# Kernel optimization log

Measured on AMD Instinct MI355X. Metric: run time of the kernel, lower is better.

The kernel has to match this reference:

```python
"""One inference step (DEPTH layers) of a hybrid decoder with parallel head groups:
RetNet multi-scale retention (chunkwise-recurrent form) || causal Conformer convolution
module, merged by one output projection, sandwich RMSNorm, dense SwiGLU FFN, and 16
Hymba-style meta tokens prepended to prompt sequences.

Inputs:
  x_prompt   (BATCH, SEQ, D_MODEL)              new prompt sequences (tokens at positions 16..SEQ+15)
  x_sample   (DEC_BATCH, DEC_SEQ, D_MODEL)      new tokens of running sequences (positions PAST_LEN..)
  state_ret  (DEPTH, DEC_BATCH, RET_HEADS, RET_HEAD_DIM, RET_HEAD_DIM)  retention recurrent state
  state_conv (DEPTH, DEC_BATCH, CONV_WIDTH-1, CONV_CH)                 last 30 GLU outputs (conv input rows)
  weights (see setup_inputs)
Returns the tuple
  (y_prompt      (BATCH, SEQ, D_MODEL),
   y_sample      (DEC_BATCH, DEC_SEQ, D_MODEL),
   ret_prompt    (DEPTH, BATCH, RET_HEADS, RET_HEAD_DIM, RET_HEAD_DIM),
   conv_prompt   (DEPTH, BATCH, CONV_WIDTH-1, CONV_CH),
   ret_sample    (DEPTH, DEC_BATCH, RET_HEADS, RET_HEAD_DIM, RET_HEAD_DIM),
   conv_sample   (DEPTH, DEC_BATCH, CONV_WIDTH-1, CONV_CH))
"""
import jax, jax.numpy as jnp
from jax import lax

D_MODEL = 1024
BATCH = 8
SEQ = 2048
DEPTH = 1
DEC_BATCH = 128
DEC_SEQ = 1
PAST_LEN = 16384

N_META = 16
RET_HEADS = 4
RET_HEAD_DIM = 128
RET_W = RET_HEADS * RET_HEAD_DIM
CONV_CH = D_MODEL - RET_W
CONV_WIDTH = 31
CHUNK = 128
ROPE_BASE = 10000.0
D_FF = ((8 * D_MODEL // 3 + 255) // 256) * 256
IN_COLS = 4 * RET_W + 2 * CONV_CH
EPS = 1e-6


def rms_norm(x, w):
    x32 = x.astype(jnp.float32)
    y = x32 * lax.rsqrt(jnp.mean(x32 * x32, axis=-1, keepdims=True) + EPS)
    return (y * w.astype(jnp.float32)).astype(x.dtype)


def log_gammas():
    return jnp.log(1.0 - 2.0 ** (-5.0 - jnp.arange(RET_HEADS, dtype=jnp.float32)))


def rotary(x, pos):
    half = RET_HEAD_DIM // 2
    inv = 1.0 / (ROPE_BASE ** jnp.linspace(0.0, 1.0, half, dtype=jnp.float32))
    ang = pos.astype(jnp.float32)[:, None] * inv[None, :]
    cos = jnp.cos(ang)[None, :, None, :]
    sin = jnp.sin(ang)[None, :, None, :]
    x1, x2 = x[..., :half], x[..., half:]
    return jnp.concatenate([x1 * cos - x2 * sin, x1 * sin + x2 * cos], axis=-1)


def retention_chunkwise(q, k, v):
    """q,k,v: (B, L, H, Dh) f32 with L = SEQ + N_META. The meta tokens form a leading
    partial chunk (front-padded with zero q/k/v rows), real tokens fill CHUNK-sized chunks.
    Exactly equal to the per-token recurrence S_t = g S_{t-1} + k_t^T v_t, o_t = q_t S_t."""
    B, L, H, Dh = q.shape
    pad = CHUNK - N_META
    padf = lambda t: jnp.pad(t, ((0, 0), (pad, 0), (0, 0), (0, 0)))
    Lp = L + pad
    nc = Lp // CHUNK
    qc = padf(q).reshape(B, nc, CHUNK, H, Dh)
    kc = padf(k).reshape(B, nc, CHUNK, H, Dh)
    vc = padf(v).reshape(B, nc, CHUNK, H, Dh)
    lg = log_gammas()
    idx = jnp.arange(CHUNK, dtype=jnp.float32)
    diff = idx[:, None] - idx[None, :]
    mask = jnp.where(diff[None] >= 0, jnp.exp(lg[:, None, None] * jnp.maximum(diff, 0.0)[None]), 0.0)
    dec_end = jnp.exp(lg[:, None] * (CHUNK - 1 - idx)[None, :])
    dec_start = jnp.exp(lg[:, None] * (idx + 1.0)[None, :])
    chunk_dec = jnp.exp(lg * CHUNK)
    scores = jnp.einsum('bnihd,bnjhd->bnhij', qc, kc) * mask[None, None]
    o_intra = jnp.einsum('bnhij,bnjhe->bnihe', scores, vc)
    kv = jnp.einsum('bnjhd,bnjhe->bnhde', kc * dec_end.T[None, None, :, :, None], vc)

    def step(R, kv_n):
        return chunk_dec[None, :, None, None] * R + kv_n, R

    R_final, R_prev = lax.scan(step, jnp.zeros((B, H, Dh, Dh), jnp.float32), jnp.moveaxis(kv, 1, 0))
    R_prev = jnp.moveaxis(R_prev, 0, 1)
    o_inter = jnp.einsum('bnihd,bnhde->bnihe', qc, R_prev) * dec_start.T[None, None, :, :, None]
    o = (o_intra + o_inter).reshape(B, Lp, H, Dh)[:, pad:]
    return o, R_final


def retention_recurrent(q, k, v, S0):
    """Per-token recurrence over the new tokens. q,k,v: (B, T, H, Dh) f32; S0: (B, H, Dh, Dh)."""
    g = jnp.exp(log_gammas())[None, :, None, None]

    def step(S, qkv):
        q_t, k_t, v_t = qkv
        S = g * S + jnp.einsum('bhd,bhe->bhde', k_t, v_t)
        return S, jnp.einsum('bhd,bhde->bhe', q_t, S)

    S, o = lax.scan(step, S0, (jnp.moveaxis(q, 1, 0), jnp.moveaxis(k, 1, 0), jnp.moveaxis(v, 1, 0)))
    return jnp.moveaxis(o, 0, 1), S


def conformer_conv(a, b, buf, conv_w, conv_b, ln_g, ln_b):
    """GLU -> causal depthwise conv (width 31, left context from buf) -> LayerNorm over channels -> swish.
    The final pointwise projection is the conv group's rows of the shared output projection."""
    u = a * jax.nn.sigmoid(b)
    cat = jnp.concatenate([buf.astype(u.dtype), u], axis=1)
    y = lax.conv_general_dilated(cat, conv_w[:, None, :].astype(u.dtype), window_strides=(1,),
                                 padding='VALID', dimension_numbers=('NWC', 'WIO', 'NWC'),
                                 feature_group_count=CONV_CH) + conv_b
    new_buf = cat[:, -(CONV_WIDTH - 1):]
    y32 = y.astype(jnp.float32)
    mu = jnp.mean(y32, axis=-1, keepdims=True)
    var = jnp.mean(jnp.square(y32 - mu), axis=-1, keepdims=True)
    yn = (y32 - mu) * lax.rsqrt(var + EPS) * ln_g.astype(jnp.float32) + ln_b.astype(jnp.float32)
    return jax.nn.silu(yn).astype(a.dtype), new_buf


def layer(h, pos, ret_state, conv_buf, n_mix_pre, n_mix_post, n_ffn_pre, n_ffn_post,
          w_in, conv_w, conv_b, ln_g, ln_b, w_out, w_ffn_in, w_ffn_out):
    B, T, _ = h.shape
    xn = rms_norm(h, n_mix_pre)
    proj = xn @ w_in
    q, k, v, g, a, b = jnp.split(proj, [RET_W, 2 * RET_W, 3 * RET_W, 4 * RET_W, 4 * RET_W + CONV_CH], axis=-1)
    heads = lambda t: t.astype(jnp.float32).reshape(B, T, RET_HEADS, RET_HEAD_DIM)
    qh = rotary(heads(q), pos)
    kh = rotary(heads(k), pos) * (RET_HEAD_DIM ** -0.5)
    vh = heads(v)
    if ret_state is None:
        o, new_ret = retention_chunkwise(qh, kh, vh)
    else:
        o, new_ret = retention_recurrent(qh, kh, vh, ret_state.astype(jnp.float32))
    o = o * lax.rsqrt(jnp.mean(o * o, axis=-1, keepdims=True) + EPS)
    ret_out = (o.reshape(B, T, RET_W) * jax.nn.silu(g.astype(jnp.float32))).astype(h.dtype)
    conv_out, new_buf = conformer_conv(a, b, conv_buf, conv_w, conv_b, ln_g, ln_b)
    mix = jnp.concatenate([ret_out, conv_out], axis=-1) @ w_out
    h = h + rms_norm(mix, n_mix_post)
    xf = rms_norm(h, n_ffn_pre)
    gate, up = jnp.split(xf @ w_ffn_in, [D_FF], axis=-1)
    h = h + rms_norm((jax.nn.silu(gate) * up) @ w_ffn_out, n_ffn_post)
    return h, new_ret, new_buf


def setup_inputs(seed: int = 0) -> dict:
    key = jax.random.key(seed)
    ks = jax.random.split(key, 20)
    f32 = jnp.float32
    nrm = lambda k, shape, s: jax.random.normal(k, shape, f32) * s
    gain = lambda k: 1.0 + nrm(k, (DEPTH, D_MODEL), 0.05)
    return {
        "x_prompt": nrm(ks[0], (BATCH, SEQ, D_MODEL), 1.0),
        "x_sample": nrm(ks[1], (DEC_BATCH, DEC_SEQ, D_MODEL), 1.0),
        "state_ret": nrm(ks[2], (DEPTH, DEC_BATCH, RET_HEADS, RET_HEAD_DIM, RET_HEAD_DIM), 0.1),
        "state_conv": nrm(ks[3], (DEPTH, DEC_BATCH, CONV_WIDTH - 1, CONV_CH), 0.5),
        "meta_tokens": nrm(ks[4], (N_META, D_MODEL), 1.0),
        "norm_mix_pre": gain(ks[5]),
        "norm_mix_post": gain(ks[6]),
        "norm_ffn_pre": gain(ks[7]),
        "norm_ffn_post": gain(ks[8]),
        "w_in": nrm(ks[9], (DEPTH, D_MODEL, IN_COLS), D_MODEL ** -0.5),
        "conv_w": nrm(ks[10], (DEPTH, CONV_WIDTH, CONV_CH), CONV_WIDTH ** -0.5),
        "conv_b": nrm(ks[11], (DEPTH, CONV_CH), 0.02),
        "conv_ln_g": 1.0 + nrm(ks[12], (DEPTH, CONV_CH), 0.05),
        "conv_ln_b": nrm(ks[13], (DEPTH, CONV_CH), 0.02),
        "w_out": nrm(ks[14], (DEPTH, RET_W + CONV_CH, D_MODEL), (RET_W + CONV_CH) ** -0.5),
        "w_ffn_in": nrm(ks[15], (DEPTH, D_MODEL, 2 * D_FF), D_MODEL ** -0.5),
        "w_ffn_out": nrm(ks[16], (DEPTH, D_FF, D_MODEL), D_FF ** -0.5),
    }


def reference(x_prompt, x_sample, state_ret, state_conv, meta_tokens, norm_mix_pre, norm_mix_post,
              norm_ffn_pre, norm_ffn_post, w_in, conv_w, conv_b, conv_ln_g, conv_ln_b, w_out,
              w_ffn_in, w_ffn_out):
    B = x_prompt.shape[0]
    meta = jnp.broadcast_to(meta_tokens.astype(x_prompt.dtype)[None], (B, N_META, D_MODEL))
    hp = jnp.concatenate([meta, x_prompt], axis=1)
    pos_p = jnp.arange(SEQ + N_META)
    hs = x_sample
    pos_s = PAST_LEN + jnp.arange(x_sample.shape[1])
    ret_p_list, conv_p_list, ret_s_list, conv_s_list = [], [], [], []
    for l in range(DEPTH):
        lw = (norm_mix_pre[l], norm_mix_post[l], norm_ffn_pre[l], norm_ffn_post[l], w_in[l], conv_w[l],
              conv_b[l], conv_ln_g[l], conv_ln_b[l], w_out[l], w_ffn_in[l], w_ffn_out[l])
        zero_buf = jnp.zeros((B, CONV_WIDTH - 1, CONV_CH), hp.dtype)
        hp, r_p, c_p = layer(hp, pos_p, None, zero_buf, *lw)
        hs, r_s, c_s = layer(hs, pos_s, state_ret[l], state_conv[l], *lw)
        ret_p_list.append(r_p); conv_p_list.append(c_p)
        ret_s_list.append(r_s); conv_s_list.append(c_s)
    y_prompt = hp[:, N_META:]
    y_sample = hs
    ret_prompt = jnp.stack(ret_p_list)
    conv_prompt = jnp.stack(conv_p_list)
    ret_sample = jnp.stack(ret_s_list)
    conv_sample = jnp.stack(conv_s_list)
    return (y_prompt, y_sample, ret_prompt, conv_prompt, ret_sample, conv_sample)
```

## Files before the change

kernel.hip:

```cpp
#include <hip/hip_runtime.h>
#include <hip/hip_cooperative_groups.h>
#include <cstdio>
#include <cstdint>
namespace cg = cooperative_groups;

#define LAS __attribute__((address_space(3)))
typedef unsigned short bf16_t;
typedef short bf16x8 __attribute__((ext_vector_type(8)));
typedef short s16x4 __attribute__((ext_vector_type(4)));
typedef float f32x4 __attribute__((ext_vector_type(4)));
typedef float f32x2 __attribute__((ext_vector_type(2)));
typedef unsigned u32x4 __attribute__((ext_vector_type(4)));
typedef unsigned u32x2 __attribute__((ext_vector_type(2)));

constexpr int D = 1024, NB = 8, SEQ = 2048, NS = 128, NMETA = 16, NH = 4, HD = 128, RW = 512, CC = 512, CW = 31, FF = 2816, INC = 3072;
constexpr int ROW_S = NB * SEQ;
constexpr int ROW_M = ROW_S + NS;
constexpr int ROW_E = ROW_M + NMETA;
constexpr int MP = 16640;
constexpr float EPS = 1e-6f;
constexpr size_t OFF_YS = (size_t)ROW_S * D, OFF_RETP = OFF_YS + (size_t)NS * D, OFF_CONVP = OFF_RETP + (size_t)NB * NH * HD * HD,
                 OFF_RETS = OFF_CONVP + (size_t)NB * 30 * CC, OFF_CONVS = OFF_RETS + (size_t)NS * NH * HD * HD;
constexpr size_t KiB = 1024, MiB = 1u << 20;
constexpr size_t WS_ROPE = 0;
constexpr size_t WS_CTL = MiB + 512 * KiB, CTL_BYTES = 16384;
constexpr size_t WS_W1T = 2 * MiB, WS_WOT = 8 * MiB, WS_W3T = 10 * MiB, WS_W4T = 21 * MiB;
constexpr size_t WS_XN = 26 * MiB + 512 * KiB;
constexpr size_t SZ_QS = (size_t)MP * 512 * 2;
constexpr size_t WS_Q = 59 * MiB, WS_K = WS_Q + SZ_QS, WS_V = WS_K + SZ_QS, WS_SG = WS_V + SZ_QS, WS_U = WS_SG + SZ_QS;
constexpr size_t WS_MIXIN = WS_U + SZ_QS;
constexpr size_t WS_KV = WS_MIXIN + (size_t)MP * 1024 * 2;
constexpr size_t WS_RP = WS_KV + (size_t)516 * 65536;
constexpr size_t WS_MIX = WS_RP + (size_t)512 * 32768;
constexpr size_t WS_ACT = WS_Q;
constexpr size_t WS_FFN = WS_KV;
constexpr size_t WS_END = WS_MIX + (size_t)MP * 1024 * 2;
static_assert(WS_END <= 256 * MiB, "ws");
static_assert(WS_ACT + (size_t)MP * FF * 2 <= WS_KV, "act overlay");
static_assert(WS_FFN + (size_t)MP * 1024 * 2 <= WS_MIX, "ffn overlay");
constexpr int LDS_BYTES = 147456;

__device__ __forceinline__ unsigned cvt_pk_bf16(float lo, float hi) { unsigned r; asm volatile("v_cvt_pk_bf16_f32 %0, %1, %2" : "=v"(r) : "v"(lo), "v"(hi)); return r; }
__device__ __forceinline__ float bf2f(unsigned short b) { return __uint_as_float(((unsigned)b) << 16); }
__device__ __forceinline__ float bflo(unsigned w) { return __uint_as_float(w << 16); }
__device__ __forceinline__ float bfhi(unsigned w) { return __uint_as_float(w & 0xffff0000u); }
__device__ __forceinline__ float wave_sum(float v) {
#pragma unroll
    for (int o = 1; o < 64; o <<= 1) v += __shfl_xor(v, o);
    return v;
}
__device__ __forceinline__ float silu_f(float x) { return x / (1.0f + __expf(-x)); }
__device__ __forceinline__ float lg2gamma(int h) { return log2f(1.0f - exp2f(-5.0f - (float)h)); }

namespace pg8 {
constexpr int BM = 256, BK = 64, HALF = 128, HTB = HALF * BK * 2, STAGE_BYTES = 8 * HTB, NXCD = 8, WGM = 8;
__device__ __forceinline__ int lds_byte(int r, int c) { const int st = (r >> 4) * 2 + (c >> 5), rr = r & 15, cc = c & 31, ob = rr * 64 + cc * 2; return st * 1024 + (ob ^ (((ob >> 9) & 1) << 5)); }
__device__ __forceinline__ void stage_rc(int b, int& R, int& C) { const int st = b / 1024, sb = b % 1024, swz = sb ^ (((sb >> 9) & 1) << 5); R = (st >> 1) * 16 + swz / 64; C = (st & 1) * 32 + (swz % 64) / 2; }
__device__ __forceinline__ int perm32(int rho) { const int n = rho >> 4, i = rho & 15; return 8 * (i >> 2) + 4 * n + (i & 3); }
struct Unit { int pm, pn; };
struct Gemm { const bf16_t* A; const bf16_t* Bt; int M, N, K; };
struct StaticOrder {
    int nM, nN, nwg, G, c;
    __device__ void init(int M, int N, int G_, int c_) { nM = M / BM; nN = N / BM; nwg = nM * nN; G = G_; c = c_; }
    __device__ bool next(int i, Unit& u) const {
        const long L = (long)i * G + c; if (L >= nwg) return false;
        int wgid = (int)L; { const int q = nwg / NXCD, r = nwg % NXCD, xcd = wgid % NXCD, off = wgid / NXCD; wgid = (xcd < r ? xcd * (q + 1) : r * (q + 1) + (xcd - r) * q) + off; }
        const int nig = WGM * nN, gid = wgid / nig, fm = gid * WGM, gsz = (nM - fm) < WGM ? (nM - fm) : WGM;
        u.pm = fm + ((wgid % nig) % gsz); u.pn = (wgid % nig) / gsz; return true;
    }
};

template <class Epi>
__device__ __forceinline__ void gemm_phase(LAS unsigned char* lds, const Gemm g, const StaticOrder& S, const Epi& E) {
    int tid_ = threadIdx.x; asm volatile("" : "+v"(tid_));
    const int tid = tid_, wid = __builtin_amdgcn_readfirstlane(tid >> 6), lane = tid & 63, wr = wid >> 2, wc = wid & 3, fr = lane & 15, fq = lane >> 4;
    const int K = g.K, nt = K / BK;
    unsigned voffA[2], voffB[2];
#pragma unroll
    for (int i = 0; i < 2; ++i) { int R, C; stage_rc(tid * 16 + i * 8192, R, C); const int Rb = ((R & ~31) + perm32(R & 31));
        voffA[i] = (unsigned)(R * K + C) * 2u; voffB[i] = (unsigned)(Rb * K + C) * 2u; }
    const size_t kstep = (size_t)(BK * 2);
    const size_t hstep = (size_t)HALF * K * 2;
    const size_t tstep = 2 * hstep;
    const unsigned ldsw = (unsigned)wid * 1024u;
    const int aoff = lds_byte(wr * 64 + fr, fq * 8), boff = lds_byte(wc * 32 + fr, fq * 8);
#define PG8_SA(b, h) (((b) * 2 + (h)) * HTB)
#define PG8_SB(b, h) ((4 + (b) * 2 + (h)) * HTB)
#define PG8_STAGE(bufoff, gbase, voff) do { _Pragma("unroll") for (int _i = 0; _i < 2; ++_i) \
        __builtin_amdgcn_global_load_lds((const unsigned*)((const char*)(gbase) + (voff)[_i]), (LAS unsigned*)(lds + (bufoff) + ldsw + _i * 8192), 16, 0, 0); } while (0)
#define PG8_LDA(dst, b, h) do { _Pragma("unroll") for (int m = 0; m < 4; ++m) _Pragma("unroll") for (int k = 0; k < 2; ++k) dst[m][k] = *(const LAS bf16x8*)(lds + PG8_SA(b, h) + aoff + m * 2048 + k * 1024); } while (0)
#define PG8_LDB(dst, b, h) do { _Pragma("unroll") for (int n = 0; n < 2; ++n) _Pragma("unroll") for (int k = 0; k < 2; ++k) dst[n][k] = *(const LAS bf16x8*)(lds + PG8_SB(b, h) + boff + n * 2048 + k * 1024); } while (0)
#define PG8_MMA(ai, bj, At, Bt) do { __builtin_amdgcn_s_setprio(1); _Pragma("unroll") for (int m = 0; m < 4; ++m) _Pragma("unroll") for (int n = 0; n < 2; ++n) _Pragma("unroll") for (int k = 0; k < 2; ++k) \
        acc[ai][bj][m][n] = __builtin_amdgcn_mfma_f32_16x16x32_bf16(Bt[n][k], At[m][k], acc[ai][bj][m][n], 0, 0, 0); __builtin_amdgcn_s_setprio(0); } while (0)
#define PG8_WAIT_V(n) asm volatile("s_waitcnt vmcnt(" #n ")" ::: "memory")
#define PG8_WAIT_L(n) asm volatile("s_waitcnt lgkmcnt(" #n ")" ::: "memory")
#define PG8_BAR __builtin_amdgcn_s_barrier()
#define PG8_SCHED __builtin_amdgcn_sched_barrier(0)
    Unit cur, nxt; int ui = 0;
    if (!S.next(0, cur)) return;
    f32x4 acc[2][2][4][2];
#pragma unroll
    for (int a = 0; a < 2; ++a)
#pragma unroll
        for (int b = 0; b < 2; ++b)
#pragma unroll
            for (int m = 0; m < 4; ++m)
#pragma unroll
                for (int n = 0; n < 2; ++n) acc[a][b][m][n] = (f32x4){0.f, 0.f, 0.f, 0.f};
    bf16x8 At[4][2], B0[2][2], B1[2][2];
    const char* cA = (const char*)g.A + (size_t)cur.pm * tstep; const char* cB = (const char*)g.Bt + (size_t)cur.pn * tstep;
    PG8_STAGE(PG8_SB(0, 0), cB, voffB); PG8_STAGE(PG8_SB(0, 1), cB + hstep, voffB); PG8_STAGE(PG8_SA(0, 0), cA, voffA); PG8_STAGE(PG8_SA(0, 1), cA + hstep, voffA);
    if (wr == 1) PG8_BAR;
    PG8_WAIT_V(2); PG8_BAR;
    PG8_STAGE(PG8_SB(1, 0), cB + kstep, voffB); PG8_STAGE(PG8_SA(1, 0), cA + kstep, voffA); PG8_STAGE(PG8_SB(1, 1), cB + hstep + kstep, voffB);
    PG8_WAIT_V(6); PG8_BAR;
    for (;;) {
        const bool has_next = S.next(ui + 1, nxt);
        const char* nA = has_next ? (const char*)g.A + (size_t)nxt.pm * tstep : cA; const char* nB = has_next ? (const char*)g.Bt + (size_t)nxt.pn * tstep : cB;
        for (int t = 0; t < nt; t += 2) {
            const bool last = (t == nt - 2);
            const char* a1 = cA + (size_t)(t + 1) * kstep;
            const char* a2 = last ? nA : cA + (size_t)(t + 2) * kstep; const char* b2 = last ? nB : cB + (size_t)(t + 2) * kstep;
            const char* a3 = a2 + kstep; const char* b3 = b2 + kstep;
            PG8_LDB(B0, 0, 0); PG8_LDB(B1, 0, 1); PG8_SCHED; PG8_LDA(At, 0, 0); PG8_STAGE(PG8_SA(1, 1), a1 + hstep, voffA);
            PG8_WAIT_V(8); PG8_WAIT_L(0); PG8_BAR; PG8_MMA(0, 0, At, B0); PG8_MMA(0, 1, At, B1); PG8_BAR; PG8_SCHED;
            PG8_LDA(At, 0, 1); PG8_STAGE(PG8_SB(0, 0), b2, voffB); PG8_STAGE(PG8_SB(0, 1), b2 + hstep, voffB); PG8_STAGE(PG8_SA(0, 0), a2, voffA);
            PG8_WAIT_V(8); PG8_WAIT_L(0); PG8_BAR; PG8_MMA(1, 0, At, B0); PG8_MMA(1, 1, At, B1); PG8_BAR; PG8_SCHED;
            PG8_LDB(B0, 1, 0); PG8_LDB(B1, 1, 1); PG8_SCHED; PG8_LDA(At, 1, 0); PG8_STAGE(PG8_SA(0, 1), a2 + hstep, voffA);
            PG8_WAIT_V(8); PG8_WAIT_L(0); PG8_BAR; PG8_MMA(0, 0, At, B0); PG8_MMA(0, 1, At, B1); PG8_BAR; PG8_SCHED;
            PG8_LDA(At, 1, 1); PG8_STAGE(PG8_SB(1, 0), b3, voffB); PG8_STAGE(PG8_SB(1, 1), b3 + hstep, voffB); PG8_STAGE(PG8_SA(1, 0), a3, voffA);
            PG8_WAIT_V(8); PG8_WAIT_L(0); PG8_BAR; PG8_MMA(1, 0, At, B0); PG8_MMA(1, 1, At, B1); PG8_BAR; PG8_SCHED;
        }
        if (wr == 0) PG8_BAR;
        E(acc, cur, wr, wc, fr, fq);
        if (!has_next) break;
#pragma unroll
        for (int a = 0; a < 2; ++a)
#pragma unroll
            for (int b = 0; b < 2; ++b)
#pragma unroll
                for (int m = 0; m < 4; ++m)
#pragma unroll
                    for (int n = 0; n < 2; ++n) acc[a][b][m][n] = (f32x4){0.f, 0.f, 0.f, 0.f};
        cur = nxt; cA = nA; cB = nB; ++ui;
        if (wr == 1) PG8_BAR;
    }
    PG8_WAIT_V(0);
    PG8_BAR;
#undef PG8_SA
#undef PG8_SB
#undef PG8_STAGE
#undef PG8_LDA
#undef PG8_LDB
#undef PG8_MMA
#undef PG8_WAIT_V
#undef PG8_WAIT_L
#undef PG8_BAR
#undef PG8_SCHED
}
}

__device__ __forceinline__ u32x4 pack8(const f32x4 a, const f32x4 b) { u32x4 w; w.x = cvt_pk_bf16(a[0], a[1]); w.y = cvt_pk_bf16(a[2], a[3]); w.z = cvt_pk_bf16(b[0], b[1]); w.w = cvt_pk_bf16(b[2], b[3]); return w; }

struct EpiPlain {
    bf16_t* O; int ldc;
    __device__ __forceinline__ void operator()(const f32x4 (&acc)[2][2][4][2], const pg8::Unit& u, int wr, int wc, int fr, int fq) const {
        const int row0 = u.pm * 256 + wr * 64 + fr, col0 = u.pn * 256 + wc * 32 + 8 * fq;
#pragma unroll
        for (int ai = 0; ai < 2; ++ai)
#pragma unroll
            for (int m = 0; m < 4; ++m) { bf16_t* rowp = O + (size_t)(row0 + ai * 128 + m * 16) * ldc + col0;
#pragma unroll
                for (int bj = 0; bj < 2; ++bj) *(u32x4*)(rowp + bj * 128) = pack8(acc[ai][bj][m][0], acc[ai][bj][m][1]); }
    }
};
struct EpiGlu {
    bf16_t* O;
    __device__ __forceinline__ void operator()(const f32x4 (&acc)[2][2][4][2], const pg8::Unit& u, int wr, int wc, int fr, int fq) const {
        const int row0 = u.pm * 256 + wr * 64 + fr, col0 = u.pn * 128 + wc * 32 + 8 * fq;
#pragma unroll
        for (int ai = 0; ai < 2; ++ai)
#pragma unroll
            for (int m = 0; m < 4; ++m) { bf16_t* rowp = O + (size_t)(row0 + ai * 128 + m * 16) * FF + col0;
                f32x4 o0, o1;
#pragma unroll
                for (int j = 0; j < 4; ++j) { o0[j] = silu_f(acc[ai][0][m][0][j]) * acc[ai][1][m][0][j]; o1[j] = silu_f(acc[ai][0][m][1][j]) * acc[ai][1][m][1][j]; }
                *(u32x4*)rowp = pack8(o0, o1); }
    }
};
struct EpiProj {
    bf16_t *Q, *Kb, *V, *SG, *U; const f32x2* rope; float* out;
    __device__ __forceinline__ void operator()(const f32x4 (&acc)[2][2][4][2], const pg8::Unit& u, int wr, int wc, int fr, int fq) const {
        const int pn = u.pn, jj0 = wc * 32 + 8 * fq;
        if (pn < 4) {
            const int sec = pn >> 1, head = (pn & 1) * 2 + (wc >> 1), dlow = (wc & 1) * 32 + 8 * fq;
            const float lg2 = lg2gamma(head);
            bf16_t* dst = sec ? Kb : Q;
#pragma unroll
            for (int ai = 0; ai < 2; ++ai)
#pragma unroll
                for (int m = 0; m < 4; ++m) {
                    const int r = u.pm * 256 + ai * 128 + wr * 64 + m * 16 + fr;
                    int pidx, li;
                    if (r < ROW_S) { pidx = 16 + (r & 2047); li = r & 127; }
                    else if (r < ROW_M) { pidx = 2064; li = 0; }
                    else if (r < ROW_E) { pidx = r - ROW_M; li = 112 + pidx; }
                    else { pidx = 0; li = 0; }
                    const float sc = sec ? 0.08838834764831845f * exp2f(-lg2 * (float)li) : exp2f(lg2 * (float)li);
                    const f32x4* rp = (const f32x4*)(rope + (size_t)pidx * 64 + dlow);
                    const f32x4 cs0 = rp[0], cs1 = rp[1], cs2 = rp[2], cs3 = rp[3];
                    const f32x4 x1a = acc[ai][0][m][0], x1b = acc[ai][0][m][1], x2a = acc[ai][1][m][0], x2b = acc[ai][1][m][1];
                    f32x4 o1a, o1b, o2a, o2b;
                    o1a[0] = (x1a[0] * cs0[0] - x2a[0] * cs0[1]) * sc; o2a[0] = (x1a[0] * cs0[1] + x2a[0] * cs0[0]) * sc;
                    o1a[1] = (x1a[1] * cs0[2] - x2a[1] * cs0[3]) * sc; o2a[1] = (x1a[1] * cs0[3] + x2a[1] * cs0[2]) * sc;
                    o1a[2] = (x1a[2] * cs1[0] - x2a[2] * cs1[1]) * sc; o2a[2] = (x1a[2] * cs1[1] + x2a[2] * cs1[0]) * sc;
                    o1a[3] = (x1a[3] * cs1[2] - x2a[3] * cs1[3]) * sc; o2a[3] = (x1a[3] * cs1[3] + x2a[3] * cs1[2]) * sc;
                    o1b[0] = (x1b[0] * cs2[0] - x2b[0] * cs2[1]) * sc; o2b[0] = (x1b[0] * cs2[1] + x2b[0] * cs2[0]) * sc;
                    o1b[1] = (x1b[1] * cs2[2] - x2b[1] * cs2[3]) * sc; o2b[1] = (x1b[1] * cs2[3] + x2b[1] * cs2[2]) * sc;
                    o1b[2] = (x1b[2] * cs3[0] - x2b[2] * cs3[1]) * sc; o2b[2] = (x1b[2] * cs3[1] + x2b[2] * cs3[0]) * sc;
                    o1b[3] = (x1b[3] * cs3[2] - x2b[3] * cs3[3]) * sc; o2b[3] = (x1b[3] * cs3[3] + x2b[3] * cs3[2]) * sc;
                    bf16_t* rowp = dst + (size_t)r * 512 + head * 128 + dlow;
                    *(u32x4*)rowp = pack8(o1a, o1b);
                    *(u32x4*)(rowp + 64) = pack8(o2a, o2b);
                }
        } else if (pn < 8) {
            bf16_t* dst = pn < 6 ? V : SG; const bool act = pn >= 6;
            const int colt = (pn & 1) * 256 + jj0;
#pragma unroll
            for (int ai = 0; ai < 2; ++ai)
#pragma unroll
                for (int m = 0; m < 4; ++m) {
                    const int r = u.pm * 256 + ai * 128 + wr * 64 + m * 16 + fr;
#pragma unroll
                    for (int bj = 0; bj < 2; ++bj) {
                        f32x4 a = acc[ai][bj][m][0], b = acc[ai][bj][m][1];
                        if (act) {
#pragma unroll
                            for (int j = 0; j < 4; ++j) { a[j] = silu_f(a[j]); b[j] = silu_f(b[j]); } }
                        *(u32x4*)(dst + (size_t)r * 512 + colt + bj * 128) = pack8(a, b); }
                }
        } else {
            const int c0 = (pn - 8) * 128 + jj0;
#pragma unroll
            for (int ai = 0; ai < 2; ++ai)
#pragma unroll
                for (int m = 0; m < 4; ++m) {
                    const int r = u.pm * 256 + ai * 128 + wr * 64 + m * 16 + fr;
                    f32x4 o0, o1;
#pragma unroll
                    for (int j = 0; j < 4; ++j) { o0[j] = acc[ai][0][m][0][j] / (1.0f + __expf(-acc[ai][1][m][0][j])); o1[j] = acc[ai][0][m][1][j] / (1.0f + __expf(-acc[ai][1][m][1][j])); }
                    *(u32x4*)(U + (size_t)r * 512 + c0) = pack8(o0, o1);
                    if (r < ROW_S) { const int s = r & 2047; if (s >= SEQ - 30) { float* p = out + OFF_CONVP + ((size_t)((r >> 11) * 30 + (s - (SEQ - 30))) * 512 + c0); *(f32x4*)p = o0; *(f32x4*)(p + 4) = o1; } }
                    else if (r < ROW_M) { float* p = out + OFF_CONVS + ((size_t)((r - ROW_S) * 30 + 29) * 512 + c0); *(f32x4*)p = o0; *(f32x4*)(p + 4) = o1; }
                }
        }
    }
};

__device__ __forceinline__ int src_w1(int n) {
    const int pn = n >> 8, j = n & 255, bj = j >> 7, jj = j & 127;
    if (pn < 4) { const int sec = pn >> 1, head = (pn & 1) * 2 + (jj >> 6), d = (jj & 63) + 64 * bj; return sec * 512 + head * 128 + d; }
    if (pn < 8) return n;
    return 2048 + 512 * bj + 128 * (pn - 8) + jj;
}
__device__ __forceinline__ int src_w3(int n) { const int pn = n >> 8, j = n & 255, bj = j >> 7, jj = j & 127; return FF * bj + 128 * pn + jj; }
template <int MODE>
__device__ __forceinline__ void p0_transpose_item(const float* W, int K, int N, bf16_t* WT, LAS float* scr, int item, int lane) {
    const int nblk = N / 32, kb = item / nblk, nb = item % nblk, k0 = 64 * kb, n0 = 32 * nb;
    const int s0 = MODE == 1 ? src_w1(n0) : MODE == 2 ? src_w3(n0) : n0;
#pragma unroll 8
    for (int i = 0; i < 32; ++i) { const int kk = 2 * i + (lane >> 5); scr[kk * 33 + (lane & 31)] = W[(size_t)(k0 + kk) * N + s0 + (lane & 31)]; }
    asm volatile("s_waitcnt lgkmcnt(0)" ::: "memory");
    const int c = lane & 7;
#pragma unroll
    for (int j = 0; j < 4; ++j) { const int n = (lane >> 3) + 8 * j; const LAS float* s = scr + (8 * c) * 33 + n;
        u32x4 o; o.x = cvt_pk_bf16(s[0 * 33], s[1 * 33]); o.y = cvt_pk_bf16(s[2 * 33], s[3 * 33]); o.z = cvt_pk_bf16(s[4 * 33], s[5 * 33]); o.w = cvt_pk_bf16(s[6 * 33], s[7 * 33]);
        *(u32x4*)(WT + (size_t)(n0 + n) * K + k0 + 8 * c) = o; }
    asm volatile("s_waitcnt lgkmcnt(0)" ::: "memory");
}
__device__ __forceinline__ void sincos_acc(float angf, float& s, float& c) {
    const double a = (double)angf; const double n = rint(a * 0.15915494309189535);
    double r = fma(-n, 6.283185307179586, a); r = fma(-n, 2.4492935982947064e-16, r);
    const double h = 0.5 * r, h2 = h * h;
    double sp = -1.0 / 1307674368000.0; sp = sp * h2 + 1.0 / 6227020800.0; sp = sp * h2 - 1.0 / 39916800.0; sp = sp * h2 + 1.0 / 362880.0; sp = sp * h2 - 1.0 / 5040.0; sp = sp * h2 + 1.0 / 120.0; sp = sp * h2 - 1.0 / 6.0; sp = sp * h2 + 1.0;
    const double sh = sp * h;
    double cp = 1.0 / 20922789888000.0; cp = cp * h2 - 1.0 / 87178291200.0; cp = cp * h2 + 1.0 / 479001600.0; cp = cp * h2 - 1.0 / 3628800.0; cp = cp * h2 + 1.0 / 40320.0; cp = cp * h2 - 1.0 / 720.0; cp = cp * h2 + 1.0 / 24.0; cp = cp * h2 - 0.5; cp = cp * h2 + 1.0;
    s = (float)(2.0 * sh * cp); c = (float)(1.0 - 2.0 * sh * sh);
}
__device__ __forceinline__ void rms_row_to_bf16(const float* xrow, const float* w, bf16_t* orow, int lane) {
    const f32x4* xr = (const f32x4*)xrow + lane; const f32x4* wr4 = (const f32x4*)w + lane;
    f32x4 v[4]; float s = 0.f;
#pragma unroll
    for (int j = 0; j < 4; ++j) { v[j] = xr[64 * j]; s += (v[j].x * v[j].x + v[j].y * v[j].y) + (v[j].z * v[j].z + v[j].w * v[j].w); }
    const float rstd = 1.0f / sqrtf(wave_sum(s) * (1.f / D) + EPS);
    u32x2* o8 = (u32x2*)orow + lane;
#pragma unroll
    for (int j = 0; j < 4; ++j) { const f32x4 g = wr4[64 * j]; u32x2 o; o.x = cvt_pk_bf16(v[j].x * rstd * g.x, v[j].y * rstd * g.y); o.y = cvt_pk_bf16(v[j].z * rstd * g.z, v[j].w * rstd * g.w); o8[64 * j] = o; }
}

__device__ __forceinline__ unsigned off_b(unsigned row, unsigned ch) { return 256u * row + 16u * (ch ^ (((row & 3) << 2) | ((row >> 2) & 3))); }
__device__ __forceinline__ void load_tile128(LAS unsigned char* img, const bf16_t* g, size_t pitch, int tid, int zrows) {
#pragma unroll
    for (int i = 0; i < 4; ++i) { const int n = tid + 512 * i, row = n >> 4, ch = n & 15;
        u32x4 v = (u32x4){0u, 0u, 0u, 0u};
        if (row >= zrows) v = *(const u32x4*)(g + (size_t)(row - zrows) * pitch + ch * 8);
        *(LAS u32x4*)(img + off_b(row, ch)) = v; }
}
__device__ __forceinline__ bf16x8 tr_read2(unsigned a0, unsigned a1) {
    s16x4 r0, r1;
    asm volatile("ds_read_b64_tr_b16 %0, %2\n\tds_read_b64_tr_b16 %1, %3\n\ts_waitcnt lgkmcnt(0)" : "=&v"(r0), "=&v"(r1) : "v"(a0), "v"(a1) : "memory");
    bf16x8 o; o[0] = r0[0]; o[1] = r0[1]; o[2] = r0[2]; o[3] = r0[3]; o[4] = r1[0]; o[5] = r1[1]; o[6] = r1[2]; o[7] = r1[3]; return o;
}

__device__ __forceinline__ void kv_compute(LAS unsigned char* lds, float* dst, float scale, int w, int lane) {
    const unsigned bK = (unsigned)(uintptr_t)lds, bV = bK + 32768u;
    const unsigned g = lane >> 4, q = (lane & 15) >> 2, p = lane & 3;
    bf16x8 Kf[4];
#pragma unroll
    for (int ks = 0; ks < 4; ++ks) Kf[ks] = tr_read2(bK + off_b(32 * ks + 8 * g + q, 2 * w + (p >> 1)) + 8 * (p & 1), bK + off_b(32 * ks + 8 * g + 4 + q, 2 * w + (p >> 1)) + 8 * (p & 1));
#pragma unroll
    for (int et = 0; et < 8; ++et) {
        f32x4 acc = (f32x4){0.f, 0.f, 0.f, 0.f};
#pragma unroll
        for (int ks = 0; ks < 4; ++ks) {
            const bf16x8 Vf = tr_read2(bV + off_b(32 * ks + 8 * g + q, 2 * et + (p >> 1)) + 8 * (p & 1), bV + off_b(32 * ks + 8 * g + 4 + q, 2 * et + (p >> 1)) + 8 * (p & 1));
            acc = __builtin_amdgcn_mfma_f32_16x16x32_bf16(Vf, Kf[ks], acc, 0, 0, 0);
        }
        *(f32x4*)(dst + (size_t)(16 * w + (lane & 15)) * 128 + 16 * et + 4 * g) = acc * scale;
    }
}

__device__ __forceinline__ void ln8_stats(const float (&y)[8], float (&mu)[8], float (&rs)[8], LAS f32x2* red, int w, int lane) {
#pragma unroll
    for (int t = 0; t < 8; ++t) { const float s = wave_sum(y[t]), qq = wave_sum(y[t] * y[t]); if (lane == 0) red[w * 8 + t] = (f32x2){s, qq}; }
    __syncthreads();
#pragma unroll
    for (int t = 0; t < 8; ++t) { float s = 0.f, qq = 0.f;
#pragma unroll
        for (int ww = 0; ww < 8; ++ww) { const f32x2 v = red[ww * 8 + t]; s += v.x; qq += v.y; }
        const float m = s * (1.f / CC); float var = qq * (1.f / CC) - m * m; var = var < 0.f ? 0.f : var; mu[t] = m; rs[t] = 1.0f / sqrtf(var + EPS); }
    __syncthreads();
}


#define XB_TMO      128
#define XB_XCNT(j)  (256  + 64 * (j))
#define XB_XSUB(j)  (1280 + 64 * (j))
#define XB_XGEN(j)  (2304 + 64 * (j))
#define XB_TOP      3328
#define XB_TOPGEN   3392
#define XCD_BAR_WORDS 3456
#define XB_SPIN_CAP (1u << 22)
__device__ __forceinline__ unsigned xb_ld(unsigned* p)              { return __hip_atomic_load(p, __ATOMIC_RELAXED, __HIP_MEMORY_SCOPE_AGENT); }
__device__ __forceinline__ unsigned xb_add(unsigned* p, unsigned v) { return __hip_atomic_fetch_add(p, v, __ATOMIC_RELAXED, __HIP_MEMORY_SCOPE_AGENT); }
__device__ __forceinline__ unsigned xb_xcc_id() { return (unsigned)__builtin_amdgcn_s_getreg((3 << 11) | 20) & 0xFu; }
#define XB_SPIN(cond, bar) do { unsigned _sp = 0; while (cond) { __builtin_amdgcn_s_sleep(1); \
    if ((++_sp & 255u) == 0u) { if (xb_ld(&(bar)[XB_TMO])) break; if (_sp > XB_SPIN_CAP) { atomicAdd(&(bar)[XB_TMO], 1u); break; } } } } while (0)
struct XcdBarrier { unsigned* bar; unsigned x; volatile LAS unsigned* st; };
__device__ __forceinline__ XcdBarrier xcd_barrier_post(unsigned* bar, volatile LAS unsigned* st) {
    XcdBarrier b; b.bar = bar; b.x = xb_xcc_id(); b.st = st;
    if (threadIdx.x == 0) (void)xb_add(&bar[XB_XCNT(b.x)], 1u);
    return b;
}
__device__ __forceinline__ void xcd_barrier_complete(unsigned* bar, unsigned x, unsigned& nloc, unsigned& nx) {
    const unsigned G = gridDim.x * gridDim.y * gridDim.z;
    unsigned sum, cnt, mine, sp = 0u;
    for (;;) {
        sum = 0u; cnt = 0u; mine = 0u;
#pragma unroll
        for (unsigned j = 0; j < 16; ++j) { const unsigned c = xb_ld(&bar[XB_XCNT(j)]); sum += c; cnt += (c > 0u) ? 1u : 0u; mine = (j == x) ? c : mine; }
        if (sum == G) break;
        __builtin_amdgcn_s_sleep(1);
        if ((++sp & 255u) == 0u) { if (xb_ld(&bar[XB_TMO])) break; if (sp > XB_SPIN_CAP) { atomicAdd(&bar[XB_TMO], 1u); break; } }
    }
    nloc = mine > 0u ? mine : 1u; nx = cnt > 0u ? cnt : 1u;
}
__device__ __forceinline__ void xcd_barrier(const XcdBarrier& b) {
    asm volatile("s_waitcnt vmcnt(0)" ::: "memory");
    __syncthreads();
    if (threadIdx.x == 0) {
        unsigned* bar = b.bar;
        __builtin_amdgcn_s_waitcnt(0);
        unsigned nloc = b.st[0], nx = b.st[1];
        if (nloc == 0u) { xcd_barrier_complete(bar, b.x, nloc, nx); b.st[0] = nloc; b.st[1] = nx; }
        const unsigned old = xb_add(&bar[XB_XSUB(b.x)], 1u);
        const unsigned gen = old / nloc;
        if (old + 1u == (gen + 1u) * nloc) {
            __builtin_amdgcn_fence(__ATOMIC_RELEASE, "agent");
            asm volatile("s_waitcnt vmcnt(0)" ::: "memory");
            const unsigned og = xb_add(&bar[XB_TOP], 1u);
            const unsigned tg = og / nx;
            if (og + 1u == (tg + 1u) * nx) xb_add(&bar[XB_TOPGEN], 1u);
            else XB_SPIN(xb_ld(&bar[XB_TOPGEN]) == tg, bar);
            __builtin_amdgcn_fence(__ATOMIC_ACQUIRE, "agent");
            xb_add(&bar[XB_XGEN(b.x)], 1u);
            asm volatile("s_waitcnt vmcnt(0)" ::: "memory");
        } else {
            XB_SPIN(xb_ld(&bar[XB_XGEN(b.x)]) == gen, bar);
            __builtin_amdgcn_fence(__ATOMIC_ACQUIRE, "agent");
            asm volatile("s_waitcnt vmcnt(0)" ::: "memory");
        }
    }
    __syncthreads();
}
#ifndef REP_MASK
#define REP_MASK 0
#endif
#ifndef EXTRA_SYNCS
#define EXTRA_SYNCS 0
#endif
#define REP_BEGIN(k) { int nrep_ = 1 + ((REP_MASK >> (k)) & 1); asm volatile("" : "+s"(nrep_)); for (int rep_ = 0; rep_ < nrep_; ++rep_) { if (rep_) GRID_SYNC();
#define REP_END } }
struct Args { const float* in[17]; float* out; unsigned char* ws; };

__global__ void __launch_bounds__(512, 2) mk_fwd(Args a) {
    extern __shared__ __attribute__((aligned(16))) unsigned char lds_raw[];
    LAS unsigned char* lds = (LAS unsigned char*)lds_raw;
    cg::grid_group grid = cg::this_grid();
    if (a.ws == nullptr) grid.sync();
    volatile LAS unsigned* bst = (volatile LAS unsigned*)(lds + 131072 + 64);
    if (threadIdx.x < 2) bst[threadIdx.x] = 0u;
    __syncthreads();
    const XcdBarrier xbar = xcd_barrier_post((unsigned*)(a.ws + WS_CTL), bst);
#define GRID_SYNC() xcd_barrier(xbar)
#define PHASE_IDS int tid = threadIdx.x; asm volatile("" : "+v"(tid)); const int lane = tid & 63, w = __builtin_amdgcn_readfirstlane(tid >> 6); (void)lane; (void)w;
    const int G = gridDim.x, bx = blockIdx.x;
    unsigned char* ws = a.ws; float* out = a.out;
    const float* x_prompt = a.in[0]; const float* x_sample = a.in[1]; const float* state_ret = a.in[2]; const float* state_conv = a.in[3]; const float* meta = a.in[4];
    const float* g_mix_pre = a.in[5]; const float* g_mix_post = a.in[6]; const float* g_ffn_pre = a.in[7]; const float* g_ffn_post = a.in[8];
    const float* w_in = a.in[9]; const float* conv_w = a.in[10]; const float* conv_b = a.in[11]; const float* ln_g = a.in[12]; const float* ln_b = a.in[13];
    const float* w_out = a.in[14]; const float* w_ffn_in = a.in[15]; const float* w_ffn_out = a.in[16];
    f32x2* ROPE = (f32x2*)(ws + WS_ROPE);
    bf16_t* W1T = (bf16_t*)(ws + WS_W1T); bf16_t* WOT = (bf16_t*)(ws + WS_WOT); bf16_t* W3T = (bf16_t*)(ws + WS_W3T); bf16_t* W4T = (bf16_t*)(ws + WS_W4T);
    bf16_t* XN = (bf16_t*)(ws + WS_XN);
    bf16_t* Qb = (bf16_t*)(ws + WS_Q); bf16_t* Kb = (bf16_t*)(ws + WS_K); bf16_t* Vb = (bf16_t*)(ws + WS_V); bf16_t* SGb = (bf16_t*)(ws + WS_SG); bf16_t* Ub = (bf16_t*)(ws + WS_U);
    bf16_t* MIXIN = (bf16_t*)(ws + WS_MIXIN); float* KV = (float*)(ws + WS_KV); bf16_t* RP = (bf16_t*)(ws + WS_RP); bf16_t* MIX = (bf16_t*)(ws + WS_MIX);
    bf16_t* ACT = (bf16_t*)(ws + WS_ACT); bf16_t* FFN = (bf16_t*)(ws + WS_FFN);

    REP_BEGIN(0) {
        PHASE_IDS
        LAS float* scr = (LAS float*)(lds + w * 16384);
        const int gw = bx * 8 + w, NGW = G * 8;
        constexpr int I1 = (D / 64) * (INC / 32), IO = (D / 64) * (D / 32), I3 = (D / 64) * (2 * FF / 32), I4 = (FF / 64) * (D / 32);
        for (int it = gw; it < I1 + IO + I3 + I4; it += NGW) {
            int r = it;
            if (r < I1) { p0_transpose_item<1>(w_in, D, INC, W1T, scr, r, lane); continue; } r -= I1;
            if (r < IO) { p0_transpose_item<0>(w_out, D, D, WOT, scr, r, lane); continue; } r -= IO;
            if (r < I3) { p0_transpose_item<2>(w_ffn_in, D, 2 * FF, W3T, scr, r, lane); continue; } r -= I3;
            p0_transpose_item<0>(w_ffn_out, FF, D, W4T, scr, r, lane);
        }
        for (int m = gw; m < MP; m += NGW) {
            bf16_t* orow = XN + (size_t)m * D;
            if (m < ROW_S) rms_row_to_bf16(x_prompt + (size_t)m * D, g_mix_pre, orow, lane);
            else if (m < ROW_M) rms_row_to_bf16(x_sample + (size_t)(m - ROW_S) * D, g_mix_pre, orow, lane);
            else if (m < ROW_E) rms_row_to_bf16(meta + (size_t)(m - ROW_M) * D, g_mix_pre, orow, lane);
            else { u32x2* o8 = (u32x2*)orow + lane;
#pragma unroll
                for (int j = 0; j < 4; ++j) o8[64 * j] = (u32x2){0u, 0u}; }
        }
        for (int idx = bx * 512 + tid; idx < 2065 * 64; idx += G * 512) {
            const int pi = idx >> 6, j = idx & 63;
            const float posf = pi == 2064 ? 16384.f : (float)pi;
            const float lin = (float)j / 63.0f;
            const float pw = (float)exp2((double)lin * 13.287712379549449);
            const float inv = 1.0f / pw;
            float s, c; sincos_acc(posf * inv, s, c);
            ROPE[idx] = (f32x2){c, s};
        }
    } REP_END
    GRID_SYNC();

    for (int es_ = 0; es_ < EXTRA_SYNCS; ++es_) GRID_SYNC();
    REP_BEGIN(1) {
        pg8::Gemm g{XN, W1T, MP, INC, D}; pg8::StaticOrder S; S.init(MP, INC, G, bx);
        EpiProj E{Qb, Kb, Vb, SGb, Ub, ROPE, out};
        pg8::gemm_phase<EpiProj>(lds, g, S, E);
    } REP_END
    GRID_SYNC();

    REP_BEGIN(2) {
        PHASE_IDS
        constexpr int N_KV = 512, N_KVM = 4, N_SR = NS * NH, N_CP = ROW_S / 32, N_CS = NS;
        constexpr int I_KVM = N_KV, I_SR = I_KVM + N_KVM, I_CP = I_SR + N_SR, I_CS = I_CP + N_CP, I_END = I_CS + N_CS;
        for (int it = bx; it < I_SR; it += G) {
            {
                const bool ismeta = it >= I_KVM;
                const int h = ismeta ? it - I_KVM : (it >> 4) & 3;
                const int row0 = ismeta ? ROW_M : (it >> 6) * SEQ + (it & 15) * 128;
                __syncthreads();
                load_tile128(lds, Kb + (size_t)row0 * 512 + h * 128, 512, tid, ismeta ? 112 : 0);
                load_tile128(lds + 32768, Vb + (size_t)row0 * 512 + h * 128, 512, tid, ismeta ? 112 : 0);
                __syncthreads();
                kv_compute(lds, KV + (size_t)it * 16384, exp2f(lg2gamma(h) * 127.f), w, lane);
            }
        }
        for (int it = I_SR + bx; it < I_CP; it += G) {
            {
                const int sr = it - I_SR, i = sr >> 2, h = sr & 3, r = ROW_S + i;
                const int e4 = tid & 31, dg = tid >> 5;
                const float gam = exp2f(lg2gamma(h));
                const float* S0 = state_ret + (size_t)sr * 16384; float* S1 = out + OFF_RETS + (size_t)sr * 16384;
                const u32x2 vv = *(const u32x2*)(Vb + (size_t)r * 512 + h * 128 + 4 * e4);
                const f32x4 v4 = (f32x4){bflo(vv.x), bfhi(vv.x), bflo(vv.y), bfhi(vv.y)};
                f32x4 oacc = (f32x4){0.f, 0.f, 0.f, 0.f};
#pragma unroll
                for (int ii = 0; ii < 8; ++ii) { const int d = dg + 16 * ii;
                    const float kd = bf2f(Kb[(size_t)r * 512 + h * 128 + d]), qd = bf2f(Qb[(size_t)r * 512 + h * 128 + d]);
                    f32x4 s = *(const f32x4*)(S0 + d * 128 + 4 * e4);
                    s = s * gam + v4 * kd;
                    *(f32x4*)(S1 + d * 128 + 4 * e4) = s;
                    oacc += s * qd; }
                LAS float* red = (LAS float*)lds;
                __syncthreads();
                *(LAS f32x4*)(red + dg * 128 + 4 * e4) = oacc;
                __syncthreads();
                if (tid < 128) { float o = 0.f;
#pragma unroll
                    for (int k = 0; k < 16; ++k) o += red[k * 128 + tid];
                    const float ss = wave_sum(o * o);
                    if (lane == 0) red[2048 + w] = ss;
                    red[2304 + tid] = o; }
                __syncthreads();
                if (tid < 128) { const float ss = red[2048] + red[2049]; const float o = red[2304 + tid] * (1.0f / sqrtf(ss * (1.f / HD) + EPS));
                    const float sg = bf2f(SGb[(size_t)r * 512 + h * 128 + tid]);
                    MIXIN[(size_t)r * 1024 + h * 128 + tid] = (bf16_t)(cvt_pk_bf16(o * sg, 0.f) & 0xffffu); }
            }
        }
        for (int it = I_CP + bx; it < I_CS; it += G) {
            {
                const int ct = it - I_CP, b = ct >> 6, s0 = (ct & 63) * 32;
                LAS bf16_t* ub = (LAS bf16_t*)lds;
                LAS float* ybuf = (LAS float*)(lds + 65536);
                LAS f32x2* stats = (LAS f32x2*)(lds + 98304);
                __syncthreads();
#pragma unroll
                for (int i8 = 0; i8 < 8; ++i8) { const int n = tid + 512 * i8; const int rho = n >> 6, ch = n & 63; const int P = 16 + s0 - 30 + rho;
                    u32x4 v = (u32x4){0u, 0u, 0u, 0u};
                    if (n < 62 * 64) {
                        if (P >= 0) { const int row = P < 16 ? ROW_M + P : b * SEQ + P - 16; v = *(const u32x4*)(Ub + (size_t)row * 512 + ch * 8); }
                        *(LAS u32x4*)(ub + rho * 512 + ch * 8) = v; } }
                float wj[31];
#pragma unroll
                for (int j = 0; j < 31; ++j) wj[j] = conv_w[j * 512 + tid];
                const float cb = conv_b[tid], lg = ln_g[tid], lb = ln_b[tid];
                __syncthreads();
                for (int grp = 0; grp < 2; ++grp) {
                    float win[46];
#pragma unroll
                    for (int k = 0; k < 46; ++k) win[k] = bf2f(ub[(grp * 16 + k) * 512 + tid]);
                    float y[16];
#pragma unroll
                    for (int t = 0; t < 16; ++t) { float acc = cb;
#pragma unroll
                        for (int j = 0; j < 31; ++j) acc += wj[j] * win[t + j];
                        y[t] = acc; ybuf[t * 512 + tid] = acc; }
                    __syncthreads();
                    { float sA = 0.f, qA = 0.f, sB = 0.f, qB = 0.f;
#pragma unroll
                      for (int k = 0; k < 8; ++k) { const float vA = ybuf[w * 512 + lane + 64 * k], vB = ybuf[(w + 8) * 512 + lane + 64 * k]; sA += vA; qA += vA * vA; sB += vB; qB += vB * vB; }
#pragma unroll
                      for (int o = 1; o < 64; o <<= 1) { const float a0 = __shfl_xor(sA, o), a1 = __shfl_xor(qA, o), a2 = __shfl_xor(sB, o), a3 = __shfl_xor(qB, o); sA += a0; qA += a1; sB += a2; qB += a3; }
                      if (lane == 0) { const float mA = sA * (1.f / CC), mB = sB * (1.f / CC); float vA = qA * (1.f / CC) - mA * mA, vB = qB * (1.f / CC) - mB * mB; vA = vA < 0.f ? 0.f : vA; vB = vB < 0.f ? 0.f : vB;
                          stats[w] = (f32x2){mA, 1.0f / sqrtf(vA + EPS)}; stats[w + 8] = (f32x2){mB, 1.0f / sqrtf(vB + EPS)}; } }
                    __syncthreads();
#pragma unroll
                    for (int t = 0; t < 16; ++t) { const f32x2 st = stats[t]; const float yn = (y[t] - st.x) * st.y * lg + lb; const int row = b * SEQ + s0 + grp * 16 + t;
                        MIXIN[(size_t)row * 1024 + 512 + tid] = (bf16_t)(cvt_pk_bf16(silu_f(yn), 0.f) & 0xffffu); }
                }
            }
        }
        for (int it = I_CS + bx; it < I_END; it += G) {
            {
                const int i = it - I_CS;
                LAS f32x2* red = (LAS f32x2*)(lds + 65536);
                float wj[31];
#pragma unroll
                for (int j = 0; j < 31; ++j) wj[j] = conv_w[j * 512 + tid];
                const float cb = conv_b[tid], lg = ln_g[tid], lb = ln_b[tid];
                float acc = cb;
                const float* bufp = state_conv + (size_t)i * 30 * 512 + tid; float* op = out + OFF_CONVS + (size_t)i * 30 * 512 + tid;
#pragma unroll
                for (int j = 0; j < 30; ++j) { const float bv = bufp[j * 512]; acc += wj[j] * bv; if (j >= 1) op[(j - 1) * 512] = bv; }
                acc += wj[30] * bf2f(Ub[(size_t)(ROW_S + i) * 512 + tid]);
                float s = acc, q = acc * acc;
#pragma unroll
                for (int o = 1; o < 64; o <<= 1) { const float a0 = __shfl_xor(s, o), a1 = __shfl_xor(q, o); s += a0; q += a1; }
                __syncthreads();
                if (lane == 0) red[w] = (f32x2){s, q};
                __syncthreads();
                float ts = 0.f, tq = 0.f;
#pragma unroll
                for (int ww = 0; ww < 8; ++ww) { const f32x2 v = red[ww]; ts += v.x; tq += v.y; }
                const float m = ts * (1.f / CC); float var = tq * (1.f / CC) - m * m; var = var < 0.f ? 0.f : var;
                const float yn = (acc - m) * (1.0f / sqrtf(var + EPS)) * lg + lb;
                MIXIN[(size_t)(ROW_S + i) * 1024 + 512 + tid] = (bf16_t)(cvt_pk_bf16(silu_f(yn), 0.f) & 0xffffu);
            }
        }
    } REP_END
    GRID_SYNC();

    REP_BEGIN(3) {
        PHASE_IDS
        for (int idx = bx * 512 + tid; idx < 32 * 4096; idx += G * 512) {
            const int bh = idx >> 12, rem = idx & 4095, h = bh & 3;
            const float lg2 = lg2gamma(h), gam = exp2f(lg2), Gam = exp2f(lg2 * 128.f);
            f32x4 R = *(const f32x4*)(KV + (size_t)(512 + h) * 16384 + rem * 4);
            for (int c = 0; c < 16; ++c) {
                const f32x4 rs = R * gam; u32x2 o; o.x = cvt_pk_bf16(rs[0], rs[1]); o.y = cvt_pk_bf16(rs[2], rs[3]);
                *(u32x2*)(RP + (size_t)(bh * 16 + c) * 16384 + rem * 4) = o;
                R = R * Gam + *(const f32x4*)(KV + (size_t)(bh * 16 + c) * 16384 + rem * 4);
            }
            *(f32x4*)(out + OFF_RETP + (size_t)bh * 16384 + rem * 4) = R;
        }
    } REP_END
    GRID_SYNC();

    REP_BEGIN(4) {
        PHASE_IDS
        const unsigned bQ = (unsigned)(uintptr_t)lds, bKi = bQ + 32768u, bV = bQ + 65536u, bR = bQ + 98304u;
        const unsigned g = lane >> 4, q = (lane & 15) >> 2, p = lane & 3, fr = lane & 15;
        for (int it = bx; it < 512; it += G) {
            const int b = it >> 6, h = (it >> 4) & 3, c = it & 15;
            const int row0 = b * SEQ + c * 128;
            __syncthreads();
            load_tile128(lds, Qb + (size_t)row0 * 512 + h * 128, 512, tid, 0);
            load_tile128(lds + 32768, Kb + (size_t)row0 * 512 + h * 128, 512, tid, 0);
            load_tile128(lds + 65536, Vb + (size_t)row0 * 512 + h * 128, 512, tid, 0);
            load_tile128(lds + 98304, RP + (size_t)it * 16384, 128, tid, 0);
            __syncthreads();
            bf16x8 Qf[4];
#pragma unroll
            for (int s = 0; s < 4; ++s) Qf[s] = *(const LAS bf16x8*)(lds + off_b(fr + 16 * w, 4 * s + g));
            f32x4 accO[8];
#pragma unroll
            for (int et = 0; et < 8; ++et) {
                f32x4 acc = (f32x4){0.f, 0.f, 0.f, 0.f};
#pragma unroll
                for (int ks = 0; ks < 4; ++ks) {
                    const bf16x8 Rf = tr_read2(bR + off_b(32 * ks + 8 * g + q, 2 * et + (p >> 1)) + 8 * (p & 1), bR + off_b(32 * ks + 8 * g + 4 + q, 2 * et + (p >> 1)) + 8 * (p & 1));
                    acc = __builtin_amdgcn_mfma_f32_16x16x32_bf16(Rf, Qf[ks], acc, 0, 0, 0);
                }
                accO[et] = acc;
            }
            for (int jp = 0; 2 * jp <= w; ++jp) {
                const int ja = 2 * jp, jb = 2 * jp + 1;
                f32x4 sa = (f32x4){0.f, 0.f, 0.f, 0.f}, sb = (f32x4){0.f, 0.f, 0.f, 0.f};
#pragma unroll
                for (int s = 0; s < 4; ++s) { const bf16x8 Kf = *(const LAS bf16x8*)(lds + 32768 + off_b(fr + 16 * ja, 4 * s + g)); sa = __builtin_amdgcn_mfma_f32_16x16x32_bf16(Kf, Qf[s], sa, 0, 0, 0); }
                if (jb <= w) {
#pragma unroll
                    for (int s = 0; s < 4; ++s) { const bf16x8 Kf = *(const LAS bf16x8*)(lds + 32768 + off_b(fr + 16 * jb, 4 * s + g)); sb = __builtin_amdgcn_mfma_f32_16x16x32_bf16(Kf, Qf[s], sb, 0, 0, 0); }
                }
                if (ja == w) {
#pragma unroll
                    for (int rg = 0; rg < 4; ++rg) if (4 * g + rg > fr) sa[rg] = 0.f; }
                if (jb == w) {
#pragma unroll
                    for (int rg = 0; rg < 4; ++rg) if (4 * g + rg > fr) sb[rg] = 0.f; }
                bf16x8 Pf;
                { const unsigned p0 = cvt_pk_bf16(sa[0], sa[1]), p1 = cvt_pk_bf16(sa[2], sa[3]), p2 = cvt_pk_bf16(sb[0], sb[1]), p3 = cvt_pk_bf16(sb[2], sb[3]);
                  Pf[0] = (short)(p0 & 0xffff); Pf[1] = (short)(p0 >> 16); Pf[2] = (short)(p1 & 0xffff); Pf[3] = (short)(p1 >> 16);
                  Pf[4] = (short)(p2 & 0xffff); Pf[5] = (short)(p2 >> 16); Pf[6] = (short)(p3 & 0xffff); Pf[7] = (short)(p3 >> 16); }
#pragma unroll
                for (int et = 0; et < 8; ++et) {
                    const bf16x8 Vf = tr_read2(bV + off_b(32 * jp + 4 * g + q, 2 * et + (p >> 1)) + 8 * (p & 1), bV + off_b(32 * jp + 16 + 4 * g + q, 2 * et + (p >> 1)) + 8 * (p & 1));
                    accO[et] = __builtin_amdgcn_mfma_f32_16x16x32_bf16(Vf, Pf, accO[et], 0, 0, 0);
                }
            }
            float ss = 0.f;
#pragma unroll
            for (int et = 0; et < 8; ++et) ss += (accO[et][0] * accO[et][0] + accO[et][1] * accO[et][1]) + (accO[et][2] * accO[et][2] + accO[et][3] * accO[et][3]);
            ss += __shfl_xor(ss, 16); ss += __shfl_xor(ss, 32);
            const float rstd = 1.0f / sqrtf(ss * (1.f / HD) + EPS);
            const int row = row0 + 16 * w + fr;
#pragma unroll
            for (int et = 0; et < 8; ++et) {
                const u32x2 sg = *(const u32x2*)(SGb + (size_t)row * 512 + h * 128 + 16 * et + 4 * g);
                u32x2 o; o.x = cvt_pk_bf16(accO[et][0] * rstd * bflo(sg.x), accO[et][1] * rstd * bfhi(sg.x)); o.y = cvt_pk_bf16(accO[et][2] * rstd * bflo(sg.y), accO[et][3] * rstd * bfhi(sg.y));
                *(u32x2*)(MIXIN + (size_t)row * 1024 + h * 128 + 16 * et + 4 * g) = o;
            }
        }
        __syncthreads();
    } REP_END
    GRID_SYNC();

    REP_BEGIN(5) {
        pg8::Gemm g{MIXIN, WOT, MP, D, D}; pg8::StaticOrder S; S.init(MP, D, G, bx);
        EpiPlain E{MIX, D};
        pg8::gemm_phase<EpiPlain>(lds, g, S, E);
    } REP_END
    GRID_SYNC();

    REP_BEGIN(6) {
        PHASE_IDS
        const int gw = bx * 8 + w, NGW = G * 8;
        for (int m = gw; m < ROW_M; m += NGW) {
            const float* hrow = m < ROW_S ? x_prompt + (size_t)m * D : x_sample + (size_t)(m - ROW_S) * D;
            const f32x4* xr = (const f32x4*)hrow + lane; const u32x2* mr = (const u32x2*)(MIX + (size_t)m * D) + lane;
            f32x4 mv[4]; float s = 0.f;
#pragma unroll
            for (int j = 0; j < 4; ++j) { const u32x2 t = mr[64 * j]; mv[j] = (f32x4){bflo(t.x), bfhi(t.x), bflo(t.y), bfhi(t.y)}; s += (mv[j].x * mv[j].x + mv[j].y * mv[j].y) + (mv[j].z * mv[j].z + mv[j].w * mv[j].w); }
            const float rstd1 = 1.0f / sqrtf(wave_sum(s) * (1.f / D) + EPS);
            f32x4 hv[4]; float s2 = 0.f;
#pragma unroll
            for (int j = 0; j < 4; ++j) { const f32x4 gp = ((const f32x4*)g_mix_post + lane)[64 * j]; hv[j] = xr[64 * j] + mv[j] * rstd1 * gp;
                s2 += (hv[j].x * hv[j].x + hv[j].y * hv[j].y) + (hv[j].z * hv[j].z + hv[j].w * hv[j].w);
                ((f32x4*)(out + (size_t)m * D) + lane)[64 * j] = hv[j]; }
            const float rstd2 = 1.0f / sqrtf(wave_sum(s2) * (1.f / D) + EPS);
            u32x2* o8 = (u32x2*)(XN + (size_t)m * D) + lane;
#pragma unroll
            for (int j = 0; j < 4; ++j) { const f32x4 gp = ((const f32x4*)g_ffn_pre + lane)[64 * j]; u32x2 o; o.x = cvt_pk_bf16(hv[j].x * rstd2 * gp.x, hv[j].y * rstd2 * gp.y); o.y = cvt_pk_bf16(hv[j].z * rstd2 * gp.z, hv[j].w * rstd2 * gp.w); o8[64 * j] = o; }
        }
    } REP_END
    GRID_SYNC();

    REP_BEGIN(7) {
        pg8::Gemm g{XN, W3T, MP, 2 * FF, D}; pg8::StaticOrder S; S.init(MP, 2 * FF, G, bx);
        EpiGlu E{ACT};
        pg8::gemm_phase<EpiGlu>(lds, g, S, E);
    } REP_END
    GRID_SYNC();

    REP_BEGIN(8) {
        pg8::Gemm g{ACT, W4T, MP, D, FF}; pg8::StaticOrder S; S.init(MP, D, G, bx);
        EpiPlain E{FFN, D};
        pg8::gemm_phase<EpiPlain>(lds, g, S, E);
    } REP_END
    GRID_SYNC();

    REP_BEGIN(9) {
        PHASE_IDS
        const int gw = bx * 8 + w, NGW = G * 8;
        for (int m = gw; m < ROW_M; m += NGW) {
            const u32x2* fr2 = (const u32x2*)(FFN + (size_t)m * D) + lane;
            f32x4 fv[4]; float s = 0.f;
#pragma unroll
            for (int j = 0; j < 4; ++j) { const u32x2 t = fr2[64 * j]; fv[j] = (f32x4){bflo(t.x), bfhi(t.x), bflo(t.y), bfhi(t.y)}; s += (fv[j].x * fv[j].x + fv[j].y * fv[j].y) + (fv[j].z * fv[j].z + fv[j].w * fv[j].w); }
            const float rstd = 1.0f / sqrtf(wave_sum(s) * (1.f / D) + EPS);
            f32x4* orow = (f32x4*)(out + (size_t)m * D) + lane;
#pragma unroll
            for (int j = 0; j < 4; ++j) { const f32x4 gp = ((const f32x4*)g_ffn_post + lane)[64 * j]; orow[64 * j] = orow[64 * j] + fv[j] * rstd * gp; }
        }
    } REP_END
}

extern "C" void kernel_launch(void* const* d_in, const int* in_sizes, int n_in, void* d_out, int out_size, void* d_ws, size_t ws_size, hipStream_t stream) {
    static int grid = 0;
    if (grid == 0) {
        int dev = 0, cus = 0, per_cu = 0;
        hipGetDevice(&dev);
        hipDeviceGetAttribute(&cus, hipDeviceAttributeMultiprocessorCount, dev);
        hipFuncSetAttribute((const void*)mk_fwd, hipFuncAttributeMaxDynamicSharedMemorySize, LDS_BYTES);
        hipOccupancyMaxActiveBlocksPerMultiprocessor(&per_cu, (const void*)mk_fwd, 512, LDS_BYTES);
        if (per_cu < 1) per_cu = 1;
        grid = cus * per_cu;
        if (ws_size < WS_END || n_in != 17) { fprintf(stderr, "kernel_launch: unexpected ws %zu / n_in %d\n", ws_size, n_in); }
    }
    Args a{};
    for (int i = 0; i < 17; ++i) a.in[i] = (const float*)d_in[i];
    a.out = (float*)d_out; a.ws = (unsigned char*)d_ws;
    hipMemsetAsync((char*)d_ws + WS_CTL, 0, CTL_BYTES, stream);
    void* args[] = {&a};
    hipError_t e = hipLaunchCooperativeKernel((const void*)mk_fwd, dim3(grid), dim3(512), args, LDS_BYTES, stream);
    if (e != hipSuccess) fprintf(stderr, "cooperative launch failed: %s (grid %d)\n", hipGetErrorString(e), grid);
}
```

Measured before the change: 761.7 us.

## Split GEMMs into full-tile and skinny tail paths and fold FFN-pre norm into weights

The GEMM phases now cover only the prompt rows with the big-tile path. The leftover decode and meta rows go through a new skinny MFMA path that splits K across waves and reduces through LDS. The FFN pre-norm gain is folded into the weight transpose as a per-K gain, and the per-row rstd is applied in the GLU epilogue, so phase 6 no longer writes the fp32 residual. That residual is kept as bf16 in XN and re-added in phase 9, which may cost some precision. The change also uses faster sigmoid intrinsics, vectorised transpose loads, batched transposed LDS reads in the retention kernel, and processes two rows per wave in the norm phases.

```diff
diff --git a/kernel.hip b/kernel.hip
--- a/kernel.hip
+++ b/kernel.hip
@@ -24,6 +24,7 @@
 constexpr size_t KiB = 1024, MiB = 1u << 20;
 constexpr size_t WS_ROPE = 0;
 constexpr size_t WS_CTL = MiB + 512 * KiB, CTL_BYTES = 16384;
+constexpr size_t WS_RS2 = MiB + 544 * KiB;
 constexpr size_t WS_W1T = 2 * MiB, WS_WOT = 8 * MiB, WS_W3T = 10 * MiB, WS_W4T = 21 * MiB;
 constexpr size_t WS_XN = 26 * MiB + 512 * KiB;
 constexpr size_t SZ_QS = (size_t)MP * 512 * 2;
@@ -49,7 +50,8 @@
     for (int o = 1; o < 64; o <<= 1) v += __shfl_xor(v, o);
     return v;
 }
-__device__ __forceinline__ float silu_f(float x) { return x / (1.0f + __expf(-x)); }
+__device__ __forceinline__ float sigm_f(float x) { return __builtin_amdgcn_rcpf(1.0f + __builtin_amdgcn_exp2f(-1.4426950408889634f * x)); }
+__device__ __forceinline__ float silu_f(float x) { return x * sigm_f(x); }
 __device__ __forceinline__ float lg2gamma(int h) { return log2f(1.0f - exp2f(-5.0f - (float)h)); }
 
 namespace pg8 {
@@ -164,98 +166,122 @@
 
 struct EpiPlain {
     bf16_t* O; int ldc;
+    __device__ __forceinline__ void row(int pn, int wc, int fq, int r, const f32x4& x1a, const f32x4& x1b, const f32x4& x2a, const f32x4& x2b) const {
+        bf16_t* rowp = O + (size_t)r * ldc + pn * 256 + wc * 32 + 8 * fq;
+        *(u32x4*)rowp = pack8(x1a, x1b); *(u32x4*)(rowp + 128) = pack8(x2a, x2b);
+    }
     __device__ __forceinline__ void operator()(const f32x4 (&acc)[2][2][4][2], const pg8::Unit& u, int wr, int wc, int fr, int fq) const {
-        const int row0 = u.pm * 256 + wr * 64 + fr, col0 = u.pn * 256 + wc * 32 + 8 * fq;
 #pragma unroll
         for (int ai = 0; ai < 2; ++ai)
 #pragma unroll
-            for (int m = 0; m < 4; ++m) { bf16_t* rowp = O + (size_t)(row0 + ai * 128 + m * 16) * ldc + col0;
-#pragma unroll
-                for (int bj = 0; bj < 2; ++bj) *(u32x4*)(rowp + bj * 128) = pack8(acc[ai][bj][m][0], acc[ai][bj][m][1]); }
+            for (int m = 0; m < 4; ++m) row(u.pn, wc, fq, u.pm * 256 + ai * 128 + wr * 64 + m * 16 + fr, acc[ai][0][m][0], acc[ai][0][m][1], acc[ai][1][m][0], acc[ai][1][m][1]);
     }
 };
 struct EpiGlu {
-    bf16_t* O;
+    bf16_t* O; const float* rs;
+    __device__ __forceinline__ void row(int pn, int wc, int fq, int r, const f32x4& x1a, const f32x4& x1b, const f32x4& x2a, const f32x4& x2b) const {
+        f32x4 o0, o1; const float sc = rs[r];
+#pragma unroll
+        for (int j = 0; j < 4; ++j) { o0[j] = silu_f(x1a[j] * sc) * (x2a[j] * sc); o1[j] = silu_f(x1b[j] * sc) * (x2b[j] * sc); }
+        *(u32x4*)(O + (size_t)r * FF + pn * 128 + wc * 32 + 8 * fq) = pack8(o0, o1);
+    }
     __device__ __forceinline__ void operator()(const f32x4 (&acc)[2][2][4][2], const pg8::Unit& u, int wr, int wc, int fr, int fq) const {
-        const int row0 = u.pm * 256 + wr * 64 + fr, col0 = u.pn * 128 + wc * 32 + 8 * fq;
 #pragma unroll
         for (int ai = 0; ai < 2; ++ai)
 #pragma unroll
-            for (int m = 0; m < 4; ++m) { bf16_t* rowp = O + (size_t)(row0 + ai * 128 + m * 16) * FF + col0;
-                f32x4 o0, o1;
-#pragma unroll
-                for (int j = 0; j < 4; ++j) { o0[j] = silu_f(acc[ai][0][m][0][j]) * acc[ai][1][m][0][j]; o1[j] = silu_f(acc[ai][0][m][1][j]) * acc[ai][1][m][1][j]; }
-                *(u32x4*)rowp = pack8(o0, o1); }
+            for (int m = 0; m < 4; ++m) row(u.pn, wc, fq, u.pm * 256 + ai * 128 + wr * 64 + m * 16 + fr, acc[ai][0][m][0], acc[ai][0][m][1], acc[ai][1][m][0], acc[ai][1][m][1]);
     }
 };
 struct EpiProj {
     bf16_t *Q, *Kb, *V, *SG, *U; const f32x2* rope; float* out;
-    __device__ __forceinline__ void operator()(const f32x4 (&acc)[2][2][4][2], const pg8::Unit& u, int wr, int wc, int fr, int fq) const {
-        const int pn = u.pn, jj0 = wc * 32 + 8 * fq;
+    __device__ __forceinline__ void row(int pn, int wc, int fq, int r, const f32x4& x1a, const f32x4& x1b, const f32x4& x2a, const f32x4& x2b) const {
+        const int jj0 = wc * 32 + 8 * fq;
         if (pn < 4) {
             const int sec = pn >> 1, head = (pn & 1) * 2 + (wc >> 1), dlow = (wc & 1) * 32 + 8 * fq;
             const float lg2 = lg2gamma(head);
             bf16_t* dst = sec ? Kb : Q;
-#pragma unroll
-            for (int ai = 0; ai < 2; ++ai)
-#pragma unroll
-                for (int m = 0; m < 4; ++m) {
-                    const int r = u.pm * 256 + ai * 128 + wr * 64 + m * 16 + fr;
-                    int pidx, li;
-                    if (r < ROW_S) { pidx = 16 + (r & 2047); li = r & 127; }
-                    else if (r < ROW_M) { pidx = 2064; li = 0; }
-                    else if (r < ROW_E) { pidx = r - ROW_M; li = 112 + pidx; }
-                    else { pidx = 0; li = 0; }
-                    const float sc = sec ? 0.08838834764831845f * exp2f(-lg2 * (float)li) : exp2f(lg2 * (float)li);
-                    const f32x4* rp = (const f32x4*)(rope + (size_t)pidx * 64 + dlow);
-                    const f32x4 cs0 = rp[0], cs1 = rp[1], cs2 = rp[2], cs3 = rp[3];
-                    const f32x4 x1a = acc[ai][0][m][0], x1b = acc[ai][0][m][1], x2a = acc[ai][1][m][0], x2b = acc[ai][1][m][1];
-                    f32x4 o1a, o1b, o2a, o2b;
-                    o1a[0] = (x1a[0] * cs0[0] - x2a[0] * cs0[1]) * sc; o2a[0] = (x1a[0] * cs0[1] + x2a[0] * cs0[0]) * sc;
-                    o1a[1] = (x1a[1] * cs0[2] - x2a[1] * cs0[3]) * sc; o2a[1] = (x1a[1] * cs0[3] + x2a[1] * cs0[2]) * sc;
-                    o1a[2] = (x1a[2] * cs1[0] - x2a[2] * cs1[1]) * sc; o2a[2] = (x1a[2] * cs1[1] + x2a[2] * cs1[0]) * sc;
-                    o1a[3] = (x1a[3] * cs1[2] - x2a[3] * cs1[3]) * sc; o2a[3] = (x1a[3] * cs1[3] + x2a[3] * cs1[2]) * sc;
-                    o1b[0] = (x1b[0] * cs2[0] - x2b[0] * cs2[1]) * sc; o2b[0] = (x1b[0] * cs2[1] + x2b[0] * cs2[0]) * sc;
-                    o1b[1] = (x1b[1] * cs2[2] - x2b[1] * cs2[3]) * sc; o2b[1] = (x1b[1] * cs2[3] + x2b[1] * cs2[2]) * sc;
-                    o1b[2] = (x1b[2] * cs3[0] - x2b[2] * cs3[1]) * sc; o2b[2] = (x1b[2] * cs3[1] + x2b[2] * cs3[0]) * sc;
-                    o1b[3] = (x1b[3] * cs3[2] - x2b[3] * cs3[3]) * sc; o2b[3] = (x1b[3] * cs3[3] + x2b[3] * cs3[2]) * sc;
-                    bf16_t* rowp = dst + (size_t)r * 512 + head * 128 + dlow;
-                    *(u32x4*)rowp = pack8(o1a, o1b);
-                    *(u32x4*)(rowp + 64) = pack8(o2a, o2b);
-                }
+            int pidx, li;
+            if (r < ROW_S) { pidx = 16 + (r & 2047); li = r & 127; }
+            else if (r < ROW_M) { pidx = 2064; li = 0; }
+            else if (r < ROW_E) { pidx = r - ROW_M; li = 112 + pidx; }
+            else { pidx = 0; li = 0; }
+            const float sc = sec ? 0.08838834764831845f * exp2f(-lg2 * (float)li) : exp2f(lg2 * (float)li);
+            const f32x4* rp = (const f32x4*)(rope + (size_t)pidx * 64 + dlow);
+            const f32x4 cs0 = rp[0], cs1 = rp[1], cs2 = rp[2], cs3 = rp[3];
+            f32x4 o1a, o1b, o2a, o2b;
+            o1a[0] = (x1a[0] * cs0[0] - x2a[0] * cs0[1]) * sc; o2a[0] = (x1a[0] * cs0[1] + x2a[0] * cs0[0]) * sc;
+            o1a[1] = (x1a[1] * cs0[2] - x2a[1] * cs0[3]) * sc; o2a[1] = (x1a[1] * cs0[3] + x2a[1] * cs0[2]) * sc;
+            o1a[2] = (x1a[2] * cs1[0] - x2a[2] * cs1[1]) * sc; o2a[2] = (x1a[2] * cs1[1] + x2a[2] * cs1[0]) * sc;
+            o1a[3] = (x1a[3] * cs1[2] - x2a[3] * cs1[3]) * sc; o2a[3] = (x1a[3] * cs1[3] + x2a[3] * cs1[2]) * sc;
+            o1b[0] = (x1b[0] * cs2[0] - x2b[0] * cs2[1]) * sc; o2b[0] = (x1b[0] * cs2[1] + x2b[0] * cs2[0]) * sc;
+            o1b[1] = (x1b[1] * cs2[2] - x2b[1] * cs2[3]) * sc; o2b[1] = (x1b[1] * cs2[3] + x2b[1] * cs2[2]) * sc;
+            o1b[2] = (x1b[2] * cs3[0] - x2b[2] * cs3[1]) * sc; o2b[2] = (x1b[2] * cs3[1] + x2b[2] * cs3[0]) * sc;
+            o1b[3] = (x1b[3] * cs3[2] - x2b[3] * cs3[3]) * sc; o2b[3] = (x1b[3] * cs3[3] + x2b[3] * cs3[2]) * sc;
+            bf16_t* rowp = dst + (size_t)r * 512 + head * 128 + dlow;
+            *(u32x4*)rowp = pack8(o1a, o1b);
+            *(u32x4*)(rowp + 64) = pack8(o2a, o2b);
         } else if (pn < 8) {
             bf16_t* dst = pn < 6 ? V : SG; const bool act = pn >= 6;
             const int colt = (pn & 1) * 256 + jj0;
-#pragma unroll
-            for (int ai = 0; ai < 2; ++ai)
-#pragma unroll
-                for (int m = 0; m < 4; ++m) {
-                    const int r = u.pm * 256 + ai * 128 + wr * 64 + m * 16 + fr;
-#pragma unroll
-                    for (int bj = 0; bj < 2; ++bj) {
-                        f32x4 a = acc[ai][bj][m][0], b = acc[ai][bj][m][1];
-                        if (act) {
-#pragma unroll
-                            for (int j = 0; j < 4; ++j) { a[j] = silu_f(a[j]); b[j] = silu_f(b[j]); } }
-                        *(u32x4*)(dst + (size_t)r * 512 + colt + bj * 128) = pack8(a, b); }
-                }
+            f32x4 a0 = x1a, b0 = x1b, a1 = x2a, b1 = x2b;
+            if (act) {
+#pragma unroll
+                for (int j = 0; j < 4; ++j) { a0[j] = silu_f(a0[j]); b0[j] = silu_f(b0[j]); a1[j] = silu_f(a1[j]); b1[j] = silu_f(b1[j]); } }
+            *(u32x4*)(dst + (size_t)r * 512 + colt) = pack8(a0, b0);
+            *(u32x4*)(dst + (size_t)r * 512 + colt + 128) = pack8(a1, b1);
         } else {
             const int c0 = (pn - 8) * 128 + jj0;
-#pragma unroll
-            for (int ai = 0; ai < 2; ++ai)
-#pragma unroll
-                for (int m = 0; m < 4; ++m) {
-                    const int r = u.pm * 256 + ai * 128 + wr * 64 + m * 16 + fr;
-                    f32x4 o0, o1;
-#pragma unroll
-                    for (int j = 0; j < 4; ++j) { o0[j] = acc[ai][0][m][0][j] / (1.0f + __expf(-acc[ai][1][m][0][j])); o1[j] = acc[ai][0][m][1][j] / (1.0f + __expf(-acc[ai][1][m][1][j])); }
-                    *(u32x4*)(U + (size_t)r * 512 + c0) = pack8(o0, o1);
-                    if (r < ROW_S) { const int s = r & 2047; if (s >= SEQ - 30) { float* p = out + OFF_CONVP + ((size_t)((r >> 11) * 30 + (s - (SEQ - 30))) * 512 + c0); *(f32x4*)p = o0; *(f32x4*)(p + 4) = o1; } }
-                    else if (r < ROW_M) { float* p = out + OFF_CONVS + ((size_t)((r - ROW_S) * 30 + 29) * 512 + c0); *(f32x4*)p = o0; *(f32x4*)(p + 4) = o1; }
-                }
-        }
+            f32x4 o0, o1;
+#pragma unroll
+            for (int j = 0; j < 4; ++j) { o0[j] = x1a[j] * sigm_f(x2a[j]); o1[j] = x1b[j] * sigm_f(x2b[j]); }
+            *(u32x4*)(U + (size_t)r * 512 + c0) = pack8(o0, o1);
+            if (r < ROW_S) { const int s = r & 2047; if (s >= SEQ - 30) { float* p = out + OFF_CONVP + ((size_t)((r >> 11) * 30 + (s - (SEQ - 30))) * 512 + c0); *(f32x4*)p = o0; *(f32x4*)(p + 4) = o1; } }
+            else if (r < ROW_M) { float* p = out + OFF_CONVS + ((size_t)((r - ROW_S) * 30 + 29) * 512 + c0); *(f32x4*)p = o0; *(f32x4*)(p + 4) = o1; }
+        }
+    }
+    __device__ __forceinline__ void operator()(const f32x4 (&acc)[2][2][4][2], const pg8::Unit& u, int wr, int wc, int fr, int fq) const {
+#pragma unroll
+        for (int ai = 0; ai < 2; ++ai)
+#pragma unroll
+            for (int m = 0; m < 4; ++m) row(u.pn, wc, fq, u.pm * 256 + ai * 128 + wr * 64 + m * 16 + fr, acc[ai][0][m][0], acc[ai][0][m][1], acc[ai][1][m][0], acc[ai][1][m][1]);
     }
 };
+
+template <class Epi, int K>
+__device__ __forceinline__ void skinny_phase(LAS unsigned char* lds, const bf16_t* A, const bf16_t* Bt, int npn, int nslab, int row_base, const Epi& E, int blk, int nblk) {
+    int tid_ = threadIdx.x; asm volatile("" : "+v"(tid_));
+    const int lane = tid_ & 63, w = __builtin_amdgcn_readfirstlane(tid_ >> 6), fr = lane & 15, fq = lane >> 4;
+    constexpr int KSL = K / 8;
+    static_assert(KSL % 32 == 0, "K slice");
+    const int ntask = npn * 4 * nslab;
+    LAS f32x4* red = (LAS f32x4*)lds;
+    for (int task = blk; task < ntask; task += nblk) {
+        const int slab = task % nslab, uu = task / nslab, wc = uu & 3, pn = uu >> 2;
+        const bf16_t* ap = A + (size_t)(row_base + 16 * slab + fr) * K + 8 * fq + w * KSL;
+        const bf16_t* b00 = Bt + (size_t)(pn * 256 + wc * 32 + pg8::perm32(fr)) * K + 8 * fq + w * KSL;
+        const bf16_t* b01 = Bt + (size_t)(pn * 256 + wc * 32 + pg8::perm32(16 + fr)) * K + 8 * fq + w * KSL;
+        const bf16_t* b10 = b00 + (size_t)128 * K; const bf16_t* b11 = b01 + (size_t)128 * K;
+        f32x4 c00 = (f32x4){0.f, 0.f, 0.f, 0.f}, c01 = c00, c10 = c00, c11 = c00;
+#pragma unroll
+        for (int k = 0; k < KSL; k += 32) {
+            const bf16x8 a = *(const bf16x8*)(ap + k);
+            const bf16x8 w00 = *(const bf16x8*)(b00 + k), w01 = *(const bf16x8*)(b01 + k), w10 = *(const bf16x8*)(b10 + k), w11 = *(const bf16x8*)(b11 + k);
+            c00 = __builtin_amdgcn_mfma_f32_16x16x32_bf16(w00, a, c00, 0, 0, 0);
+            c01 = __builtin_amdgcn_mfma_f32_16x16x32_bf16(w01, a, c01, 0, 0, 0);
+            c10 = __builtin_amdgcn_mfma_f32_16x16x32_bf16(w10, a, c10, 0, 0, 0);
+            c11 = __builtin_amdgcn_mfma_f32_16x16x32_bf16(w11, a, c11, 0, 0, 0);
+        }
+        __syncthreads();
+        red[(w * 4 + 0) * 64 + lane] = c00; red[(w * 4 + 1) * 64 + lane] = c01; red[(w * 4 + 2) * 64 + lane] = c10; red[(w * 4 + 3) * 64 + lane] = c11;
+        __syncthreads();
+        if (w == 0) {
+#pragma unroll
+            for (int ww = 1; ww < 8; ++ww) { c00 += red[(ww * 4 + 0) * 64 + lane]; c01 += red[(ww * 4 + 1) * 64 + lane]; c10 += red[(ww * 4 + 2) * 64 + lane]; c11 += red[(ww * 4 + 3) * 64 + lane]; }
+            E.row(pn, wc, fq, row_base + 16 * slab + fr, c00, c01, c10, c11);
+        }
+    }
+    __syncthreads();
+}
 
 __device__ __forceinline__ int src_w1(int n) {
     const int pn = n >> 8, j = n & 255, bj = j >> 7, jj = j & 127;
@@ -265,11 +291,18 @@
 }
 __device__ __forceinline__ int src_w3(int n) { const int pn = n >> 8, j = n & 255, bj = j >> 7, jj = j & 127; return FF * bj + 128 * pn + jj; }
 template <int MODE>
-__device__ __forceinline__ void p0_transpose_item(const float* W, int K, int N, bf16_t* WT, LAS float* scr, int item, int lane) {
+__device__ __forceinline__ void p0_transpose_item(const float* W, int K, int N, bf16_t* WT, LAS float* scr, int item, int lane, const float* kgain = nullptr) {
     const int nblk = N / 32, kb = item / nblk, nb = item % nblk, k0 = 64 * kb, n0 = 32 * nb;
     const int s0 = MODE == 1 ? src_w1(n0) : MODE == 2 ? src_w3(n0) : n0;
-#pragma unroll 8
-    for (int i = 0; i < 32; ++i) { const int kk = 2 * i + (lane >> 5); scr[kk * 33 + (lane & 31)] = W[(size_t)(k0 + kk) * N + s0 + (lane & 31)]; }
+    { const int kr = lane >> 3, c4 = lane & 7;
+      f32x4 v[8];
+#pragma unroll
+      for (int i = 0; i < 8; ++i) v[i] = *(const f32x4*)(W + (size_t)(k0 + 8 * i + kr) * N + s0 + 4 * c4);
+      if (kgain) {
+#pragma unroll
+          for (int i = 0; i < 8; ++i) v[i] = v[i] * kgain[k0 + 8 * i + kr]; }
+#pragma unroll
+      for (int i = 0; i < 8; ++i) { LAS float* sp = scr + (8 * i + kr) * 33 + 4 * c4; sp[0] = v[i].x; sp[1] = v[i].y; sp[2] = v[i].z; sp[3] = v[i].w; } }
     asm volatile("s_waitcnt lgkmcnt(0)" ::: "memory");
     const int c = lane & 7;
 #pragma unroll
@@ -312,20 +345,34 @@
     bf16x8 o; o[0] = r0[0]; o[1] = r0[1]; o[2] = r0[2]; o[3] = r0[3]; o[4] = r1[0]; o[5] = r1[1]; o[6] = r1[2]; o[7] = r1[3]; return o;
 }
 
+__device__ __forceinline__ bf16x8 cat4(const s16x4 r0, const s16x4 r1) { bf16x8 o; o[0] = r0[0]; o[1] = r0[1]; o[2] = r0[2]; o[3] = r0[3]; o[4] = r1[0]; o[5] = r1[1]; o[6] = r1[2]; o[7] = r1[3]; return o; }
+__device__ __forceinline__ void tr_read8(unsigned a0, unsigned a1, bf16x8 (&f)[4]) {
+    s16x4 r0, r1, r2, r3, r4, r5, r6, r7;
+    asm volatile("ds_read_b64_tr_b16 %0, %8\n\tds_read_b64_tr_b16 %1, %9\n\tds_read_b64_tr_b16 %2, %8 offset:8192\n\tds_read_b64_tr_b16 %3, %9 offset:8192\n\t"
+                 "ds_read_b64_tr_b16 %4, %8 offset:16384\n\tds_read_b64_tr_b16 %5, %9 offset:16384\n\tds_read_b64_tr_b16 %6, %8 offset:24576\n\tds_read_b64_tr_b16 %7, %9 offset:24576\n\ts_waitcnt lgkmcnt(0)"
+                 : "=&v"(r0), "=&v"(r1), "=&v"(r2), "=&v"(r3), "=&v"(r4), "=&v"(r5), "=&v"(r6), "=&v"(r7) : "v"(a0), "v"(a1) : "memory");
+    f[0] = cat4(r0, r1); f[1] = cat4(r2, r3); f[2] = cat4(r4, r5); f[3] = cat4(r6, r7);
+}
+__device__ __forceinline__ void tr_read4x2(unsigned a0, unsigned a1, unsigned a2, unsigned a3, bf16x8 (&f)[4]) {
+    s16x4 r0, r1, r2, r3, r4, r5, r6, r7;
+    asm volatile("ds_read_b64_tr_b16 %0, %8\n\tds_read_b64_tr_b16 %1, %8 offset:4096\n\tds_read_b64_tr_b16 %2, %9\n\tds_read_b64_tr_b16 %3, %9 offset:4096\n\t"
+                 "ds_read_b64_tr_b16 %4, %10\n\tds_read_b64_tr_b16 %5, %10 offset:4096\n\tds_read_b64_tr_b16 %6, %11\n\tds_read_b64_tr_b16 %7, %11 offset:4096\n\ts_waitcnt lgkmcnt(0)"
+                 : "=&v"(r0), "=&v"(r1), "=&v"(r2), "=&v"(r3), "=&v"(r4), "=&v"(r5), "=&v"(r6), "=&v"(r7) : "v"(a0), "v"(a1), "v"(a2), "v"(a3) : "memory");
+    f[0] = cat4(r0, r1); f[1] = cat4(r2, r3); f[2] = cat4(r4, r5); f[3] = cat4(r6, r7);
+}
+
 __device__ __forceinline__ void kv_compute(LAS unsigned char* lds, float* dst, float scale, int w, int lane) {
     const unsigned bK = (unsigned)(uintptr_t)lds, bV = bK + 32768u;
     const unsigned g = lane >> 4, q = (lane & 15) >> 2, p = lane & 3;
     bf16x8 Kf[4];
-#pragma unroll
-    for (int ks = 0; ks < 4; ++ks) Kf[ks] = tr_read2(bK + off_b(32 * ks + 8 * g + q, 2 * w + (p >> 1)) + 8 * (p & 1), bK + off_b(32 * ks + 8 * g + 4 + q, 2 * w + (p >> 1)) + 8 * (p & 1));
+    tr_read8(bK + off_b(8 * g + q, 2 * w + (p >> 1)) + 8 * (p & 1), bK + off_b(8 * g + 4 + q, 2 * w + (p >> 1)) + 8 * (p & 1), Kf);
 #pragma unroll
     for (int et = 0; et < 8; ++et) {
         f32x4 acc = (f32x4){0.f, 0.f, 0.f, 0.f};
-#pragma unroll
-        for (int ks = 0; ks < 4; ++ks) {
-            const bf16x8 Vf = tr_read2(bV + off_b(32 * ks + 8 * g + q, 2 * et + (p >> 1)) + 8 * (p & 1), bV + off_b(32 * ks + 8 * g + 4 + q, 2 * et + (p >> 1)) + 8 * (p & 1));
-            acc = __builtin_amdgcn_mfma_f32_16x16x32_bf16(Vf, Kf[ks], acc, 0, 0, 0);
-        }
+        bf16x8 Vf[4];
+        tr_read8(bV + off_b(8 * g + q, 2 * et + (p >> 1)) + 8 * (p & 1), bV + off_b(8 * g + 4 + q, 2 * et + (p >> 1)) + 8 * (p & 1), Vf);
+#pragma unroll
+        for (int ks = 0; ks < 4; ++ks) acc = __builtin_amdgcn_mfma_f32_16x16x32_bf16(Vf[ks], Kf[ks], acc, 0, 0, 0);
         *(f32x4*)(dst + (size_t)(16 * w + (lane & 15)) * 128 + 16 * et + 4 * g) = acc * scale;
     }
 }
@@ -435,6 +482,7 @@
     bf16_t* XN = (bf16_t*)(ws + WS_XN);
     bf16_t* Qb = (bf16_t*)(ws + WS_Q); bf16_t* Kb = (bf16_t*)(ws + WS_K); bf16_t* Vb = (bf16_t*)(ws + WS_V); bf16_t* SGb = (bf16_t*)(ws + WS_SG); bf16_t* Ub = (bf16_t*)(ws + WS_U);
     bf16_t* MIXIN = (bf16_t*)(ws + WS_MIXIN); float* KV = (float*)(ws + WS_KV); bf16_t* RP = (bf16_t*)(ws + WS_RP); bf16_t* MIX = (bf16_t*)(ws + WS_MIX);
+    float* RS2 = (float*)(ws + WS_RS2);
     bf16_t* ACT = (bf16_t*)(ws + WS_ACT); bf16_t* FFN = (bf16_t*)(ws + WS_FFN);
 
     REP_BEGIN(0) {
@@ -446,17 +494,27 @@
             int r = it;
             if (r < I1) { p0_transpose_item<1>(w_in, D, INC, W1T, scr, r, lane); continue; } r -= I1;
             if (r < IO) { p0_transpose_item<0>(w_out, D, D, WOT, scr, r, lane); continue; } r -= IO;
-            if (r < I3) { p0_transpose_item<2>(w_ffn_in, D, 2 * FF, W3T, scr, r, lane); continue; } r -= I3;
+            if (r < I3) { p0_transpose_item<2>(w_ffn_in, D, 2 * FF, W3T, scr, r, lane, g_ffn_pre); continue; } r -= I3;
             p0_transpose_item<0>(w_ffn_out, FF, D, W4T, scr, r, lane);
         }
-        for (int m = gw; m < MP; m += NGW) {
-            bf16_t* orow = XN + (size_t)m * D;
-            if (m < ROW_S) rms_row_to_bf16(x_prompt + (size_t)m * D, g_mix_pre, orow, lane);
-            else if (m < ROW_M) rms_row_to_bf16(x_sample + (size_t)(m - ROW_S) * D, g_mix_pre, orow, lane);
-            else if (m < ROW_E) rms_row_to_bf16(meta + (size_t)(m - ROW_M) * D, g_mix_pre, orow, lane);
-            else { u32x2* o8 = (u32x2*)orow + lane;
-#pragma unroll
-                for (int j = 0; j < 4; ++j) o8[64 * j] = (u32x2){0u, 0u}; }
+        for (int m0 = 2 * gw; m0 < ROW_E; m0 += 2 * NGW) {
+            const float* s0p = m0 < ROW_S ? x_prompt + (size_t)m0 * D : m0 < ROW_M ? x_sample + (size_t)(m0 - ROW_S) * D : meta + (size_t)(m0 - ROW_M) * D;
+            const int m1 = m0 + 1;
+            const float* s1p = m1 < ROW_S ? x_prompt + (size_t)m1 * D : m1 < ROW_M ? x_sample + (size_t)(m1 - ROW_S) * D : meta + (size_t)(m1 - ROW_M) * D;
+            const f32x4* xa = (const f32x4*)s0p + lane; const f32x4* xb = (const f32x4*)s1p + lane; const f32x4* wr4 = (const f32x4*)g_mix_pre + lane;
+            f32x4 va[4], vb[4]; float sa = 0.f, sb = 0.f;
+#pragma unroll
+            for (int j = 0; j < 4; ++j) { va[j] = xa[64 * j]; vb[j] = xb[64 * j]; }
+#pragma unroll
+            for (int j = 0; j < 4; ++j) { sa += (va[j].x * va[j].x + va[j].y * va[j].y) + (va[j].z * va[j].z + va[j].w * va[j].w); sb += (vb[j].x * vb[j].x + vb[j].y * vb[j].y) + (vb[j].z * vb[j].z + vb[j].w * vb[j].w); }
+#pragma unroll
+            for (int o = 1; o < 64; o <<= 1) { const float ta = __shfl_xor(sa, o), tb = __shfl_xor(sb, o); sa += ta; sb += tb; }
+            const float ra = 1.0f / sqrtf(sa * (1.f / D) + EPS), rb = 1.0f / sqrtf(sb * (1.f / D) + EPS);
+            u32x2* oa = (u32x2*)(XN + (size_t)m0 * D) + lane; u32x2* ob = (u32x2*)(XN + (size_t)m1 * D) + lane;
+#pragma unroll
+            for (int j = 0; j < 4; ++j) { const f32x4 g = wr4[64 * j]; u32x2 o;
+                o.x = cvt_pk_bf16(va[j].x * ra * g.x, va[j].y * ra * g.y); o.y = cvt_pk_bf16(va[j].z * ra * g.z, va[j].w * ra * g.w); oa[64 * j] = o;
+                o.x = cvt_pk_bf16(vb[j].x * rb * g.x, vb[j].y * rb * g.y); o.y = cvt_pk_bf16(vb[j].z * rb * g.z, vb[j].w * rb * g.w); ob[64 * j] = o; }
         }
         for (int idx = bx * 512 + tid; idx < 2065 * 64; idx += G * 512) {
             const int pi = idx >> 6, j = idx & 63;
@@ -472,9 +530,10 @@
 
     for (int es_ = 0; es_ < EXTRA_SYNCS; ++es_) GRID_SYNC();
     REP_BEGIN(1) {
-        pg8::Gemm g{XN, W1T, MP, INC, D}; pg8::StaticOrder S; S.init(MP, INC, G, bx);
+        pg8::Gemm g{XN, W1T, ROW_S, INC, D}; pg8::StaticOrder S; S.init(ROW_S, INC, G, bx);
         EpiProj E{Qb, Kb, Vb, SGb, Ub, ROPE, out};
         pg8::gemm_phase<EpiProj>(lds, g, S, E);
+        skinny_phase<EpiProj, D>(lds, XN, W1T, INC / 256, 9, ROW_S, E, bx, G);
     } REP_END
     GRID_SYNC();
 
@@ -531,7 +590,8 @@
                 const int ct = it - I_CP, b = ct >> 6, s0 = (ct & 63) * 32;
                 LAS bf16_t* ub = (LAS bf16_t*)lds;
                 LAS float* ybuf = (LAS float*)(lds + 65536);
-                LAS f32x2* stats = (LAS f32x2*)(lds + 98304);
+                LAS f32x2* stats = (LAS f32x2*)(lds + 131072 + 256);
+                const int cp = tid & 255, th = tid >> 8;
                 __syncthreads();
 #pragma unroll
                 for (int i8 = 0; i8 < 8; ++i8) { const int n = tid + 512 * i8; const int rho = n >> 6, ch = n & 63; const int P = 16 + s0 - 30 + rho;
@@ -539,34 +599,43 @@
                     if (n < 62 * 64) {
                         if (P >= 0) { const int row = P < 16 ? ROW_M + P : b * SEQ + P - 16; v = *(const u32x4*)(Ub + (size_t)row * 512 + ch * 8); }
                         *(LAS u32x4*)(ub + rho * 512 + ch * 8) = v; } }
-                float wj[31];
-#pragma unroll
-                for (int j = 0; j < 31; ++j) wj[j] = conv_w[j * 512 + tid];
-                const float cb = conv_b[tid], lg = ln_g[tid], lb = ln_b[tid];
-                __syncthreads();
-                for (int grp = 0; grp < 2; ++grp) {
-                    float win[46];
-#pragma unroll
-                    for (int k = 0; k < 46; ++k) win[k] = bf2f(ub[(grp * 16 + k) * 512 + tid]);
-                    float y[16];
-#pragma unroll
-                    for (int t = 0; t < 16; ++t) { float acc = cb;
-#pragma unroll
-                        for (int j = 0; j < 31; ++j) acc += wj[j] * win[t + j];
-                        y[t] = acc; ybuf[t * 512 + tid] = acc; }
-                    __syncthreads();
-                    { float sA = 0.f, qA = 0.f, sB = 0.f, qB = 0.f;
-#pragma unroll
-                      for (int k = 0; k < 8; ++k) { const float vA = ybuf[w * 512 + lane + 64 * k], vB = ybuf[(w + 8) * 512 + lane + 64 * k]; sA += vA; qA += vA * vA; sB += vB; qB += vB * vB; }
-#pragma unroll
-                      for (int o = 1; o < 64; o <<= 1) { const float a0 = __shfl_xor(sA, o), a1 = __shfl_xor(qA, o), a2 = __shfl_xor(sB, o), a3 = __shfl_xor(qB, o); sA += a0; qA += a1; sB += a2; qB += a3; }
-                      if (lane == 0) { const float mA = sA * (1.f / CC), mB = sB * (1.f / CC); float vA = qA * (1.f / CC) - mA * mA, vB = qB * (1.f / CC) - mB * mB; vA = vA < 0.f ? 0.f : vA; vB = vB < 0.f ? 0.f : vB;
-                          stats[w] = (f32x2){mA, 1.0f / sqrtf(vA + EPS)}; stats[w + 8] = (f32x2){mB, 1.0f / sqrtf(vB + EPS)}; } }
-                    __syncthreads();
-#pragma unroll
-                    for (int t = 0; t < 16; ++t) { const f32x2 st = stats[t]; const float yn = (y[t] - st.x) * st.y * lg + lb; const int row = b * SEQ + s0 + grp * 16 + t;
-                        MIXIN[(size_t)row * 1024 + 512 + tid] = (bf16_t)(cvt_pk_bf16(silu_f(yn), 0.f) & 0xffffu); }
+                f32x2 wj[31];
+#pragma unroll
+                for (int j = 0; j < 31; ++j) wj[j] = *(const f32x2*)(conv_w + j * 512 + 2 * cp);
+                const f32x2 cb = *(const f32x2*)(conv_b + 2 * cp), lg = *(const f32x2*)(ln_g + 2 * cp), lb = *(const f32x2*)(ln_b + 2 * cp);
+                __syncthreads();
+                {
+                    f32x2 acc[16];
+#pragma unroll
+                    for (int t = 0; t < 16; ++t) acc[t] = cb;
+#pragma unroll
+                    for (int k = 0; k < 46; ++k) { const unsigned uw = *(const LAS unsigned*)(ub + (th * 16 + k) * 512 + 2 * cp); const f32x2 v = (f32x2){bflo(uw), bfhi(uw)};
+#pragma unroll
+                        for (int t = 0; t < 16; ++t) if (k - t >= 0 && k - t <= 30) acc[t] = __builtin_elementwise_fma(wj[k - t], v, acc[t]); }
+#pragma unroll
+                    for (int t = 0; t < 16; ++t) *(LAS f32x2*)(ybuf + (th * 16 + t) * 512 + 2 * cp) = acc[t];
                 }
+                __syncthreads();
+                { float sv[4], qv[4];
+#pragma unroll
+                  for (int i = 0; i < 4; ++i) { float s = 0.f, q = 0.f;
+#pragma unroll
+                      for (int k = 0; k < 8; ++k) { const float v = ybuf[(4 * w + i) * 512 + lane + 64 * k]; s += v; q += v * v; }
+                      sv[i] = s; qv[i] = q; }
+#pragma unroll
+                  for (int o = 1; o < 64; o <<= 1) {
+                      float a[4], c[4];
+#pragma unroll
+                      for (int i = 0; i < 4; ++i) { a[i] = __shfl_xor(sv[i], o); c[i] = __shfl_xor(qv[i], o); }
+#pragma unroll
+                      for (int i = 0; i < 4; ++i) { sv[i] += a[i]; qv[i] += c[i]; } }
+                  if (lane == 0) {
+#pragma unroll
+                      for (int i = 0; i < 4; ++i) { const float m = sv[i] * (1.f / CC); float var = qv[i] * (1.f / CC) - m * m; var = var < 0.f ? 0.f : var; stats[4 * w + i] = (f32x2){m, 1.0f / sqrtf(var + EPS)}; } } }
+                __syncthreads();
+#pragma unroll
+                for (int t = 0; t < 16; ++t) { const f32x2 st = stats[th * 16 + t]; const f32x2 yv = *(const LAS f32x2*)(ybuf + (th * 16 + t) * 512 + 2 * cp); const f32x2 yn = (yv - st.x) * st.y * lg + lb; const int row = b * SEQ + s0 + th * 16 + t;
+                    *(unsigned*)(MIXIN + (size_t)row * 1024 + 512 + 2 * cp) = cvt_pk_bf16(silu_f(yn.x), silu_f(yn.y)); }
             }
         }
         for (int it = I_CS + bx; it < I_END; it += G) {
@@ -635,11 +704,10 @@
 #pragma unroll
             for (int et = 0; et < 8; ++et) {
                 f32x4 acc = (f32x4){0.f, 0.f, 0.f, 0.f};
-#pragma unroll
-                for (int ks = 0; ks < 4; ++ks) {
-                    const bf16x8 Rf = tr_read2(bR + off_b(32 * ks + 8 * g + q, 2 * et + (p >> 1)) + 8 * (p & 1), bR + off_b(32 * ks + 8 * g + 4 + q, 2 * et + (p >> 1)) + 8 * (p & 1));
-                    acc = __builtin_amdgcn_mfma_f32_16x16x32_bf16(Rf, Qf[ks], acc, 0, 0, 0);
-                }
+                bf16x8 Rf[4];
+                tr_read8(bR + off_b(8 * g + q, 2 * et + (p >> 1)) + 8 * (p & 1), bR + off_b(8 * g + 4 + q, 2 * et + (p >> 1)) + 8 * (p & 1), Rf);
+#pragma unroll
+                for (int ks = 0; ks < 4; ++ks) acc = __builtin_amdgcn_mfma_f32_16x16x32_bf16(Rf[ks], Qf[ks], acc, 0, 0, 0);
                 accO[et] = acc;
             }
             for (int jp = 0; 2 * jp <= w; ++jp) {
@@ -662,9 +730,12 @@
                   Pf[0] = (short)(p0 & 0xffff); Pf[1] = (short)(p0 >> 16); Pf[2] = (short)(p1 & 0xffff); Pf[3] = (short)(p1 >> 16);
                   Pf[4] = (short)(p2 & 0xffff); Pf[5] = (short)(p2 >> 16); Pf[6] = (short)(p3 & 0xffff); Pf[7] = (short)(p3 >> 16); }
 #pragma unroll
-                for (int et = 0; et < 8; ++et) {
-                    const bf16x8 Vf = tr_read2(bV + off_b(32 * jp + 4 * g + q, 2 * et + (p >> 1)) + 8 * (p & 1), bV + off_b(32 * jp + 16 + 4 * g + q, 2 * et + (p >> 1)) + 8 * (p & 1));
-                    accO[et] = __builtin_amdgcn_mfma_f32_16x16x32_bf16(Vf, Pf, accO[et], 0, 0, 0);
+                for (int eg = 0; eg < 2; ++eg) {
+                    bf16x8 Vf[4];
+                    tr_read4x2(bV + off_b(32 * jp + 4 * g + q, 2 * (4 * eg + 0) + (p >> 1)) + 8 * (p & 1), bV + off_b(32 * jp + 4 * g + q, 2 * (4 * eg + 1) + (p >> 1)) + 8 * (p & 1),
+                               bV + off_b(32 * jp + 4 * g + q, 2 * (4 * eg + 2) + (p >> 1)) + 8 * (p & 1), bV + off_b(32 * jp + 4 * g + q, 2 * (4 * eg + 3) + (p >> 1)) + 8 * (p & 1), Vf);
+#pragma unroll
+                    for (int e2 = 0; e2 < 4; ++e2) accO[4 * eg + e2] = __builtin_amdgcn_mfma_f32_16x16x32_bf16(Vf[e2], Pf, accO[4 * eg + e2], 0, 0, 0);
                 }
             }
             float ss = 0.f;
@@ -685,61 +756,83 @@
     GRID_SYNC();
 
     REP_BEGIN(5) {
-        pg8::Gemm g{MIXIN, WOT, MP, D, D}; pg8::StaticOrder S; S.init(MP, D, G, bx);
+        pg8::Gemm g{MIXIN, WOT, ROW_S, D, D}; pg8::StaticOrder S; S.init(ROW_S, D, G, bx);
         EpiPlain E{MIX, D};
         pg8::gemm_phase<EpiPlain>(lds, g, S, E);
+        skinny_phase<EpiPlain, D>(lds, MIXIN, WOT, D / 256, 8, ROW_S, E, bx, G);
     } REP_END
     GRID_SYNC();
 
     REP_BEGIN(6) {
         PHASE_IDS
         const int gw = bx * 8 + w, NGW = G * 8;
-        for (int m = gw; m < ROW_M; m += NGW) {
-            const float* hrow = m < ROW_S ? x_prompt + (size_t)m * D : x_sample + (size_t)(m - ROW_S) * D;
-            const f32x4* xr = (const f32x4*)hrow + lane; const u32x2* mr = (const u32x2*)(MIX + (size_t)m * D) + lane;
-            f32x4 mv[4]; float s = 0.f;
-#pragma unroll
-            for (int j = 0; j < 4; ++j) { const u32x2 t = mr[64 * j]; mv[j] = (f32x4){bflo(t.x), bfhi(t.x), bflo(t.y), bfhi(t.y)}; s += (mv[j].x * mv[j].x + mv[j].y * mv[j].y) + (mv[j].z * mv[j].z + mv[j].w * mv[j].w); }
-            const float rstd1 = 1.0f / sqrtf(wave_sum(s) * (1.f / D) + EPS);
-            f32x4 hv[4]; float s2 = 0.f;
-#pragma unroll
-            for (int j = 0; j < 4; ++j) { const f32x4 gp = ((const f32x4*)g_mix_post + lane)[64 * j]; hv[j] = xr[64 * j] + mv[j] * rstd1 * gp;
-                s2 += (hv[j].x * hv[j].x + hv[j].y * hv[j].y) + (hv[j].z * hv[j].z + hv[j].w * hv[j].w);
-                ((f32x4*)(out + (size_t)m * D) + lane)[64 * j] = hv[j]; }
-            const float rstd2 = 1.0f / sqrtf(wave_sum(s2) * (1.f / D) + EPS);
-            u32x2* o8 = (u32x2*)(XN + (size_t)m * D) + lane;
-#pragma unroll
-            for (int j = 0; j < 4; ++j) { const f32x4 gp = ((const f32x4*)g_ffn_pre + lane)[64 * j]; u32x2 o; o.x = cvt_pk_bf16(hv[j].x * rstd2 * gp.x, hv[j].y * rstd2 * gp.y); o.y = cvt_pk_bf16(hv[j].z * rstd2 * gp.z, hv[j].w * rstd2 * gp.w); o8[64 * j] = o; }
+        for (int m0 = 2 * gw; m0 < ROW_M; m0 += 2 * NGW) {
+            f32x4 xv[2][4]; u32x2 mt[2][4];
+#pragma unroll
+            for (int rr = 0; rr < 2; ++rr) { const int m = m0 + rr;
+                const float* hrow = m < ROW_S ? x_prompt + (size_t)m * D : x_sample + (size_t)(m - ROW_S) * D;
+                const f32x4* xr = (const f32x4*)hrow + lane; const u32x2* mr = (const u32x2*)(MIX + (size_t)m * D) + lane;
+#pragma unroll
+                for (int j = 0; j < 4; ++j) { xv[rr][j] = xr[64 * j]; mt[rr][j] = mr[64 * j]; } }
+            f32x4 mv[2][4]; float s[2] = {0.f, 0.f};
+#pragma unroll
+            for (int rr = 0; rr < 2; ++rr)
+#pragma unroll
+                for (int j = 0; j < 4; ++j) { const u32x2 t = mt[rr][j]; mv[rr][j] = (f32x4){bflo(t.x), bfhi(t.x), bflo(t.y), bfhi(t.y)}; s[rr] += (mv[rr][j].x * mv[rr][j].x + mv[rr][j].y * mv[rr][j].y) + (mv[rr][j].z * mv[rr][j].z + mv[rr][j].w * mv[rr][j].w); }
+#pragma unroll
+            for (int o = 1; o < 64; o <<= 1) { const float ta = __shfl_xor(s[0], o), tb = __shfl_xor(s[1], o); s[0] += ta; s[1] += tb; }
+            float s2[2] = {0.f, 0.f};
+#pragma unroll
+            for (int rr = 0; rr < 2; ++rr) { const float rstd1 = 1.0f / sqrtf(s[rr] * (1.f / D) + EPS);
+                u32x2* o8 = (u32x2*)(XN + (size_t)(m0 + rr) * D) + lane;
+#pragma unroll
+                for (int j = 0; j < 4; ++j) { const f32x4 gp = ((const f32x4*)g_mix_post + lane)[64 * j]; const f32x4 hv = xv[rr][j] + mv[rr][j] * rstd1 * gp;
+                    s2[rr] += (hv.x * hv.x + hv.y * hv.y) + (hv.z * hv.z + hv.w * hv.w);
+                    u32x2 o; o.x = cvt_pk_bf16(hv.x, hv.y); o.y = cvt_pk_bf16(hv.z, hv.w); o8[64 * j] = o; } }
+#pragma unroll
+            for (int o = 1; o < 64; o <<= 1) { const float ta = __shfl_xor(s2[0], o), tb = __shfl_xor(s2[1], o); s2[0] += ta; s2[1] += tb; }
+            if (lane == 0) { RS2[m0] = 1.0f / sqrtf(s2[0] * (1.f / D) + EPS); RS2[m0 + 1] = 1.0f / sqrtf(s2[1] * (1.f / D) + EPS); }
         }
     } REP_END
     GRID_SYNC();
 
     REP_BEGIN(7) {
-        pg8::Gemm g{XN, W3T, MP, 2 * FF, D}; pg8::StaticOrder S; S.init(MP, 2 * FF, G, bx);
-        EpiGlu E{ACT};
+        pg8::Gemm g{XN, W3T, ROW_S, 2 * FF, D}; pg8::StaticOrder S; S.init(ROW_S, 2 * FF, G, bx);
+        EpiGlu E{ACT, RS2};
         pg8::gemm_phase<EpiGlu>(lds, g, S, E);
+        if (bx >= G / 2) skinny_phase<EpiGlu, D>(lds, XN, W3T, 2 * FF / 256, 8, ROW_S, E, bx - G / 2, G / 2);
     } REP_END
     GRID_SYNC();
 
     REP_BEGIN(8) {
-        pg8::Gemm g{ACT, W4T, MP, D, FF}; pg8::StaticOrder S; S.init(MP, D, G, bx);
+        pg8::Gemm g{ACT, W4T, ROW_S, D, FF}; pg8::StaticOrder S; S.init(ROW_S, D, G, bx);
         EpiPlain E{FFN, D};
         pg8::gemm_phase<EpiPlain>(lds, g, S, E);
+        skinny_phase<EpiPlain, FF>(lds, ACT, W4T, D / 256, 8, ROW_S, E, bx, G);
     } REP_END
     GRID_SYNC();
 
     REP_BEGIN(9) {
         PHASE_IDS
         const int gw = bx * 8 + w, NGW = G * 8;
-        for (int m = gw; m < ROW_M; m += NGW) {
-            const u32x2* fr2 = (const u32x2*)(FFN + (size_t)m * D) + lane;
-            f32x4 fv[4]; float s = 0.f;
-#pragma unroll
-            for (int j = 0; j < 4; ++j) { const u32x2 t = fr2[64 * j]; fv[j] = (f32x4){bflo(t.x), bfhi(t.x), bflo(t.y), bfhi(t.y)}; s += (fv[j].x * fv[j].x + fv[j].y * fv[j].y) + (fv[j].z * fv[j].z + fv[j].w * fv[j].w); }
-            const float rstd = 1.0f / sqrtf(wave_sum(s) * (1.f / D) + EPS);
-            f32x4* orow = (f32x4*)(out + (size_t)m * D) + lane;
-#pragma unroll
-            for (int j = 0; j < 4; ++j) { const f32x4 gp = ((const f32x4*)g_ffn_post + lane)[64 * j]; orow[64 * j] = orow[64 * j] + fv[j] * rstd * gp; }
+        for (int m0 = 2 * gw; m0 < ROW_M; m0 += 2 * NGW) {
+            u32x2 ft[2][4], ht[2][4];
+#pragma unroll
+            for (int rr = 0; rr < 2; ++rr) { const u32x2* fr2 = (const u32x2*)(FFN + (size_t)(m0 + rr) * D) + lane; const u32x2* hr = (const u32x2*)(XN + (size_t)(m0 + rr) * D) + lane;
+#pragma unroll
+                for (int j = 0; j < 4; ++j) { ft[rr][j] = fr2[64 * j]; ht[rr][j] = hr[64 * j]; } }
+            f32x4 fv[2][4]; float s[2] = {0.f, 0.f};
+#pragma unroll
+            for (int rr = 0; rr < 2; ++rr)
+#pragma unroll
+                for (int j = 0; j < 4; ++j) { const u32x2 t = ft[rr][j]; fv[rr][j] = (f32x4){bflo(t.x), bfhi(t.x), bflo(t.y), bfhi(t.y)}; s[rr] += (fv[rr][j].x * fv[rr][j].x + fv[rr][j].y * fv[rr][j].y) + (fv[rr][j].z * fv[rr][j].z + fv[rr][j].w * fv[rr][j].w); }
+#pragma unroll
+            for (int o = 1; o < 64; o <<= 1) { const float ta = __shfl_xor(s[0], o), tb = __shfl_xor(s[1], o); s[0] += ta; s[1] += tb; }
+#pragma unroll
+            for (int rr = 0; rr < 2; ++rr) { const float rstd = 1.0f / sqrtf(s[rr] * (1.f / D) + EPS);
+                f32x4* orow = (f32x4*)(out + (size_t)(m0 + rr) * D) + lane;
+#pragma unroll
+                for (int j = 0; j < 4; ++j) { const f32x4 gp = ((const f32x4*)g_ffn_post + lane)[64 * j]; const u32x2 t = ht[rr][j]; const f32x4 h1 = (f32x4){bflo(t.x), bfhi(t.x), bflo(t.y), bfhi(t.y)}; orow[64 * j] = h1 + fv[rr][j] * rstd * gp; } }
         }
     } REP_END
 }
```

Result: faster. 677.3 us (-11.1%).
